# Performance work log

Hardware: AMD Instinct MI355X
Metric: run time of the kernel (lower is better)

The kernel has to match this reference:

```python
"""Hybrid interleaved decoder trunk (4 layers), causal.

Layer i uses token mixer (i mod 3): 0 = LongNet-style dilated sliding-window
attention with ALiBi, 1 = RWKV-7 time mixing, 2 = short gated convolution.
Every layer: x += mixer(rmsnorm(x)); x += convFFN(rmsnorm(x));
x += sigmoid(rmsnorm(x) @ Wg) * (p[i] @ Wp). One final RMSNorm.

Inputs:  x (BATCH, SEQ, D_MODEL), p (DEPTH, BATCH, SEQ, 256), parameters.
Output:  (BATCH, SEQ, D_MODEL).
"""
import jax, jax.numpy as jnp
from jax import lax

D_MODEL = 2048
BATCH = 4
SEQ = 2048
DEPTH = 4

N_MIXERS = 3
N_ATTN_LAYERS = (DEPTH + 2) // 3
N_RWKV_LAYERS = (DEPTH + 1) // 3
N_CONV_LAYERS = DEPTH // 3
PLE_DIM = 256
NORM_EPS = 1e-6
NEG_INF = -1e30

ATTN_GROUPS = ((128, 1), (512, 4), (2048, 16))
N_GROUPS = 3
ATTN_HEADS = 16
ATTN_HEAD_DIM = D_MODEL // ATTN_HEADS
ATTN_BLOCK = 128

RWKV_HEAD_SIZE = 64
RWKV_HEADS = D_MODEL // RWKV_HEAD_SIZE
RWKV_DECAY_LORA = 96
RWKV_A_LORA = 96
RWKV_GATE_LORA = 256
RWKV_GN_EPS = 6.4e-4

CONV_WIDTH = 3

D_FF = 5632
FFN_CONV_WIDTH = 3


def rms_norm(x, g):
    xf = x.astype(jnp.float32)
    y = xf * lax.rsqrt(jnp.mean(xf * xf, axis=-1, keepdims=True) + NORM_EPS)
    return (y * g.astype(jnp.float32)).astype(x.dtype)


def causal_dwconv(u, w):
    width = w.shape[0]
    s = u.shape[1]
    up = jnp.pad(u, ((0, 0), (width - 1, 0), (0, 0)))
    y = up[:, 0:s] * w[0]
    for j in range(1, width):
        y = y + up[:, j:j + s] * w[j]
    return y


def alibi_slopes():
    n = N_GROUPS * ATTN_HEADS
    idx = jnp.arange(1, n + 1, dtype=jnp.float32)
    return (2.0 ** (-8.0 * idx / n)).reshape(N_GROUPS, ATTN_HEADS)


def dilated_window_attention(q, k, v, window, dilation, slopes):
    """q,k,v: (B,S,H,E). Query t attends to keys t - j*dilation, j = 0..window//dilation.
    Keys are gathered by stride: position t = l*dilation + r lives in residue subsequence r,
    where the pattern is a causal sliding window of window//dilation steps (banded blocks).
    Returns out (B,S,H,E) and log-denominator lse (B,S,H)."""
    b, s, h, e = q.shape
    n_back = window // dilation
    L = s // dilation
    nb = -(-L // ATTN_BLOCK)
    Lp = nb * ATTN_BLOCK

    def to_blocks(t):
        t = t.reshape(b, L, dilation, h, e)
        t = jnp.pad(t, ((0, 0), (0, Lp - L), (0, 0), (0, 0), (0, 0)))
        return t.reshape(b, nb, ATTN_BLOCK, dilation, h, e)

    def with_prev(t):
        prev = jnp.pad(t, ((0, 0), (1, 0), (0, 0), (0, 0), (0, 0), (0, 0)))[:, :-1]
        return jnp.concatenate([prev, t], axis=2)

    qb = to_blocks(q)
    kw = with_prev(to_blocks(k))
    vw = with_prev(to_blocks(v))

    scale = ATTN_HEAD_DIM ** -0.5
    scores = jnp.einsum('bnqrhe,bnkrhe->bnrhqk', qb, kw,
                        preferred_element_type=jnp.float32) * scale
    qi = jnp.arange(ATTN_BLOCK)[:, None]
    kj = jnp.arange(2 * ATTN_BLOCK)[None, :]
    dist = qi + ATTN_BLOCK - kj
    first = (jnp.arange(nb) == 0)[:, None, None]
    valid = (dist >= 0) & (dist <= n_back) & jnp.logical_not(first & (kj < ATTN_BLOCK))
    bias = -(slopes.astype(jnp.float32)[:, None, None] * (dist * dilation).astype(jnp.float32)[None])
    scores = scores + bias[None, None, None]
    scores = jnp.where(valid[None, :, None, None], scores, NEG_INF)
    m = jnp.max(scores, axis=-1, keepdims=True)
    pr = jnp.exp(scores - m)
    denom = jnp.sum(pr, axis=-1, keepdims=True)
    out = jnp.einsum('bnrhqk,bnkrhe->bnqrhe', (pr / denom).astype(v.dtype), vw)
    lse = (m + jnp.log(denom))[..., 0]
    out = out.reshape(b, Lp, dilation, h, e)[:, :L].reshape(b, s, h, e)
    lse = lse.transpose(0, 1, 4, 2, 3).reshape(b, Lp, dilation, h)[:, :L].reshape(b, s, h)
    return out, lse


def attention_mixer(h, w_qkv, w_o, slopes):
    b, s, _ = h.shape
    qkv = (h @ w_qkv).reshape(b, s, N_GROUPS, 3, ATTN_HEADS, ATTN_HEAD_DIM)
    outs, lses = [], []
    for g, (window, dil) in enumerate(ATTN_GROUPS):
        o, l = dilated_window_attention(qkv[:, :, g, 0], qkv[:, :, g, 1], qkv[:, :, g, 2],
                                        window, dil, slopes[g])
        outs.append(o)
        lses.append(l)
    outs = jnp.stack(outs, 0)
    alpha = jax.nn.softmax(jnp.stack(lses, 0), axis=0)
    o = jnp.sum(alpha[..., None].astype(outs.dtype) * outs, axis=0)
    return o.reshape(b, s, ATTN_HEADS * ATTN_HEAD_DIM) @ w_o


def rwkv7_mixer(h, mu, w_rkv, w0, w_w1, w_w2, a0, w_a1, w_a2, w_g1, w_g2,
                k_k, k_a, r_k, ln_g, ln_b, w_o):
    b, s, d = h.shape
    H, N = RWKV_HEADS, RWKV_HEAD_SIZE
    xx = jnp.pad(h, ((0, 0), (1, 0), (0, 0)))[:, :-1] - h
    x_rkv = h[None] + xx[None] * mu[:3, None, None, :]
    xw = h + xx * mu[3]
    xa = h + xx * mu[4]
    xg = h + xx * mu[5]
    rkv = jnp.einsum('nbsd,nde->nbse', x_rkv, w_rkv)
    r, k, v = rkv[0], rkv[1], rkv[2]
    w_log = -jax.nn.softplus(-(w0 + jnp.tanh(xw @ w_w1) @ w_w2)) - 0.5
    a = jax.nn.sigmoid(a0 + (xa @ w_a1) @ w_a2)
    g = jax.nn.sigmoid(xg @ w_g1) @ w_g2

    kk = (k * k_k).reshape(b, s, H, N).astype(jnp.float32)
    kk = kk / jnp.maximum(jnp.sqrt(jnp.sum(kk * kk, axis=-1, keepdims=True)), 1e-12)
    k = k * (1 + (a - 1) * k_a)
    decay = jnp.exp(-jnp.exp(w_log.astype(jnp.float32)))

    rh = r.reshape(b, s, H, N)
    kh = k.reshape(b, s, H, N)
    vh = v.reshape(b, s, H, N)
    ah = a.reshape(b, s, H, N).astype(jnp.float32)

    def tm(t):
        return jnp.moveaxis(t.astype(jnp.float32), 1, 0)

    seq_in = (tm(rh), tm(decay.reshape(b, s, H, N)), tm(kh), tm(vh), tm(-kk), tm(kk * ah))

    def step(state, inp):
        r_t, w_t, k_t, v_t, a_t, b_t = inp
        sa = jnp.einsum('bhvk,bhk->bhv', state, a_t)
        state = (state * w_t[:, :, None, :] + sa[..., None] * b_t[:, :, None, :]
                 + v_t[..., None] * k_t[:, :, None, :])
        y_t = jnp.einsum('bhvk,bhk->bhv', state, r_t)
        return state, y_t

    state0 = jnp.zeros((b, H, N, N), jnp.float32)
    _, y = lax.scan(step, state0, seq_in)
    y = jnp.moveaxis(y, 0, 1)
    mean = jnp.mean(y, axis=-1, keepdims=True)
    var = jnp.mean(jnp.square(y - mean), axis=-1, keepdims=True)
    y = ((y - mean) * lax.rsqrt(var + RWKV_GN_EPS)).reshape(b, s, d)
    y = (y * ln_g.astype(jnp.float32) + ln_b.astype(jnp.float32)).astype(h.dtype)
    bonus = jnp.sum(rh * kh * r_k, axis=-1, keepdims=True) * vh
    y = y + bonus.reshape(b, s, d)
    return (y * g) @ w_o


def short_conv_mixer(h, w_in, conv_w, w_out):
    bcu = h @ w_in
    gate_b, gate_c, u = jnp.split(bcu, 3, axis=-1)
    y = causal_dwconv(gate_c * u, conv_w)
    return (gate_b * y) @ w_out


def conv_ffn(h, w_gu, conv_w, conv_b, w_down):
    gate, up = jnp.split(h @ w_gu, 2, axis=-1)
    gate = causal_dwconv(gate, conv_w) + conv_b
    return (jax.nn.silu(gate) * up) @ w_down


def setup_inputs(seed: int = 0) -> dict:
    key = jax.random.key(seed)
    ks = iter(jax.random.split(key, 64))
    f32 = jnp.float32
    D, F = D_MODEL, D_FF

    def nrm(shape, scale):
        return jax.random.normal(next(ks), shape, f32) * scale

    def gain(shape):
        return 1.0 + nrm(shape, 0.02)

    nA, nB, nC = N_ATTN_LAYERS, N_RWKV_LAYERS, N_CONV_LAYERS
    inp = {}
    inp['x'] = nrm((BATCH, SEQ, D), 1.0)
    inp['p'] = nrm((DEPTH, BATCH, SEQ, PLE_DIM), 1.0)
    inp['attn_norm'] = gain((nA, D))
    inp['attn_w_qkv'] = nrm((nA, D, N_GROUPS * 3 * ATTN_HEADS * ATTN_HEAD_DIM), D ** -0.5)
    inp['attn_w_o'] = nrm((nA, ATTN_HEADS * ATTN_HEAD_DIM, D), (ATTN_HEADS * ATTN_HEAD_DIM) ** -0.5)
    inp['rwkv_norm'] = gain((nB, D))
    inp['rwkv_mu'] = jax.random.uniform(next(ks), (nB, 6, D), f32)
    inp['rwkv_w_rkv'] = nrm((nB, 3, D, D), D ** -0.5)
    inp['rwkv_w0'] = jax.random.uniform(next(ks), (nB, D), f32, -6.0, -1.0)
    inp['rwkv_w_w1'] = nrm((nB, D, RWKV_DECAY_LORA), D ** -0.5)
    inp['rwkv_w_w2'] = nrm((nB, RWKV_DECAY_LORA, D), RWKV_DECAY_LORA ** -0.5)
    inp['rwkv_a0'] = nrm((nB, D), 0.1)
    inp['rwkv_w_a1'] = nrm((nB, D, RWKV_A_LORA), D ** -0.5)
    inp['rwkv_w_a2'] = nrm((nB, RWKV_A_LORA, D), RWKV_A_LORA ** -0.5)
    inp['rwkv_w_g1'] = nrm((nB, D, RWKV_GATE_LORA), D ** -0.5)
    inp['rwkv_w_g2'] = nrm((nB, RWKV_GATE_LORA, D), RWKV_GATE_LORA ** -0.5)
    inp['rwkv_k_k'] = 0.85 + nrm((nB, D), 0.02)
    inp['rwkv_k_a'] = 1.0 + nrm((nB, D), 0.02)
    inp['rwkv_r_k'] = nrm((nB, RWKV_HEADS, RWKV_HEAD_SIZE), 0.1)
    inp['rwkv_ln_g'] = gain((nB, D))
    inp['rwkv_ln_b'] = nrm((nB, D), 0.01)
    inp['rwkv_w_o'] = nrm((nB, D, D), D ** -0.5)
    inp['conv_norm'] = gain((nC, D))
    inp['conv_w_in'] = nrm((nC, D, 3 * D), D ** -0.5)
    inp['conv_w'] = nrm((nC, CONV_WIDTH, D), CONV_WIDTH ** -0.5)
    inp['conv_w_out'] = nrm((nC, D, D), D ** -0.5)
    inp['ffn_norm'] = gain((DEPTH, D))
    inp['ffn_w_gu'] = nrm((DEPTH, D, 2 * F), D ** -0.5)
    inp['ffn_conv_w'] = nrm((DEPTH, FFN_CONV_WIDTH, F), FFN_CONV_WIDTH ** -0.5)
    inp['ffn_conv_b'] = nrm((DEPTH, F), 0.01)
    inp['ffn_w_down'] = nrm((DEPTH, F, D), F ** -0.5)
    inp['ple_w_proj'] = nrm((DEPTH, PLE_DIM, D), PLE_DIM ** -0.5)
    inp['ple_norm'] = gain((DEPTH, D))
    inp['ple_w_gate'] = nrm((DEPTH, D, D), D ** -0.5)
    inp['final_norm'] = gain((D,))
    return inp


def reference(x, p, attn_norm, attn_w_qkv, attn_w_o,
              rwkv_norm, rwkv_mu, rwkv_w_rkv, rwkv_w0, rwkv_w_w1, rwkv_w_w2,
              rwkv_a0, rwkv_w_a1, rwkv_w_a2, rwkv_w_g1, rwkv_w_g2,
              rwkv_k_k, rwkv_k_a, rwkv_r_k, rwkv_ln_g, rwkv_ln_b, rwkv_w_o,
              conv_norm, conv_w_in, conv_w, conv_w_out,
              ffn_norm, ffn_w_gu, ffn_conv_w, ffn_conv_b, ffn_w_down,
              ple_w_proj, ple_norm, ple_w_gate, final_norm):
    slopes = alibi_slopes()
    for i in range(DEPTH):
        kind, j = i % N_MIXERS, i // N_MIXERS
        if kind == 0:
            h = rms_norm(x, attn_norm[j])
            x = x + attention_mixer(h, attn_w_qkv[j], attn_w_o[j], slopes)
        elif kind == 1:
            h = rms_norm(x, rwkv_norm[j])
            x = x + rwkv7_mixer(h, rwkv_mu[j], rwkv_w_rkv[j], rwkv_w0[j], rwkv_w_w1[j], rwkv_w_w2[j],
                                rwkv_a0[j], rwkv_w_a1[j], rwkv_w_a2[j], rwkv_w_g1[j], rwkv_w_g2[j],
                                rwkv_k_k[j], rwkv_k_a[j], rwkv_r_k[j], rwkv_ln_g[j], rwkv_ln_b[j],
                                rwkv_w_o[j])
        else:
            h = rms_norm(x, conv_norm[j])
            x = x + short_conv_mixer(h, conv_w_in[j], conv_w[j], conv_w_out[j])
        h = rms_norm(x, ffn_norm[i])
        x = x + conv_ffn(h, ffn_w_gu[i], ffn_conv_w[i], ffn_conv_b[i], ffn_w_down[i])
        gate = jax.nn.sigmoid(rms_norm(x, ple_norm[i]) @ ple_w_gate[i])
        x = x + gate * (p[i] @ ple_w_proj[i])
    return rms_norm(x, final_norm)
```

## Files before the change

### kernel.hip

```cpp
#include <hip/hip_runtime.h>
#include <cstdio>
#include <cstdint>
__device__ __forceinline__ int fresh_lane() { int l; asm volatile("v_mbcnt_lo_u32_b32 %0, -1, 0\n\tv_mbcnt_hi_u32_b32 %0, -1, %0" : "=v"(l)); return l; }
#ifndef PROBE_PH
#define PROBE_PH -1
#define PROBE_PH2 -1
#define PROBE_REPS 0
#endif
#ifndef MK_PER_PHASE
#define MK_PER_PHASE 0
#endif
namespace pg8 {
#define PG8_LAS __attribute__((address_space(3)))
typedef unsigned short bf16_t;
typedef short bf16x8 __attribute__((ext_vector_type(8)));
typedef float f32x4 __attribute__((ext_vector_type(4)));
typedef unsigned u32x4 __attribute__((ext_vector_type(4)));
constexpr int BM = 256, BK = 64, HALF = 128, HTB = HALF * BK * 2  , STAGE_BYTES = 8 * HTB, NXCD = 8, WGM = 8;

__host__ __device__ __forceinline__ int lds_byte(int r, int c) { const int st = (r >> 4) * 2 + (c >> 5), rr = r & 15, cc = c & 31, ob = rr * 64 + cc * 2; return st * 1024 + (ob ^ (((ob >> 9) & 1) << 5)); }
__host__ __device__ __forceinline__ void stage_rc(int b, int& R, int& C) { const int st = b / 1024, sb = b % 1024, swz = sb ^ (((sb >> 9) & 1) << 5); R = (st >> 1) * 16 + swz / 64; C = (st & 1) * 32 + (swz % 64) / 2; }
__host__ __device__ __forceinline__ int perm32(int rho) { const int n = rho >> 4, i = rho & 15; return 8 * (i >> 2) + 4 * n + (i & 3); }

struct Unit { int pm, pn; };
struct Gemm { const bf16_t* A; const bf16_t* Bt; int M, N, K; size_t a_stride; int grp, nsplit;
    __device__ __forceinline__ int asel(int pn) const { return pn < nsplit ? pn / grp : pn - nsplit + nsplit / grp; } };

struct StaticOrder {
    int nM, nN, nwg, G, c;
    __host__ __device__ void init(int M, int N, int G_, int c_) { nM = M / BM; nN = N / BM; nwg = nM * nN; G = G_; c = c_; }
    __host__ __device__ bool next(int i, Unit& u) const {
        const long L = (long)i * G + c; if (L >= nwg) return false;
        int wgid = (int)L; { const int q = nwg / NXCD, r = nwg % NXCD, xcd = wgid % NXCD, off = wgid / NXCD; wgid = (xcd < r ? xcd * (q + 1) : r * (q + 1) + (xcd - r) * q) + off; }
        const int nig = WGM * nN, gid = wgid / nig, fm = gid * WGM, gsz = (nM - fm) < WGM ? (nM - fm) : WGM;
        u.pm = fm + ((wgid % nig) % gsz); u.pn = (wgid % nig) / gsz; return true;
    }
    __device__ __forceinline__ void a_ready(const Unit&) const {}
    __device__ __forceinline__ void done(const Unit&) const {}
};

__device__ __forceinline__ unsigned cvt_pk_bf16(float lo, float hi) { unsigned r; asm volatile("v_cvt_pk_bf16_f32 %0, %1, %2" : "=v"(r) : "v"(lo), "v"(hi)); return r; }
typedef float f32x2 __attribute__((ext_vector_type(2)));
typedef unsigned u32x2 __attribute__((ext_vector_type(2)));
constexpr int DM = 2048;
constexpr int NPART = 32;
__device__ __forceinline__ float bf2f(unsigned short b) { return __uint_as_float(((unsigned)b) << 16); }
__device__ __forceinline__ float fast_sigmoid(float z) { return __builtin_amdgcn_rcpf(1.0f + __expf(-z)); }

__device__ __forceinline__ void rows_rstd(const float* ssq, int row0, int fq, float (&rs)[2][4]) {
#pragma unroll
    for (int ai = 0; ai < 2; ++ai)
#pragma unroll
        for (int m = 0; m < 4; ++m) { const f32x4* p = (const f32x4*)(ssq + (size_t)(row0 + ai * HALF + m * 16) * NPART + fq * 8); const f32x4 a = p[0], b = p[1];
            float s = ((a[0] + a[1]) + (a[2] + a[3])) + ((b[0] + b[1]) + (b[2] + b[3])); s += __shfl_xor(s, 16); s += __shfl_xor(s, 32);
            rs[ai][m] = __builtin_amdgcn_rsqf(s * (1.0f / (float)DM) + 1e-6f); }
}

template <bool SCALE> struct EpiScaleBf16 {
    static constexpr bool PERM = true, AFTER_DRAIN = false;
    bf16_t* O; int ldc; const float* ssq; int split_cols; size_t split_stride;
    __device__ __forceinline__ void operator()(const f32x4 (&acc)[2][2][4][2], const Unit& u, int wr, int wc, int fr, int fq) const {
        const int row0 = u.pm * BM + wr * 64 + fr; int colt = u.pn * BM; bf16_t* base = O;
        if (split_cols) { const int t = colt / split_cols; base += (size_t)t * split_stride; colt -= t * split_cols; }
        const int col0 = colt + wc * 32 + 8 * fq;
        float rs[2][4];
        if (SCALE) rows_rstd(ssq, row0, fq, rs);
#pragma unroll
        for (int ai = 0; ai < 2; ++ai)
#pragma unroll
            for (int m = 0; m < 4; ++m) { bf16_t* rowp = base + (size_t)(row0 + ai * HALF + m * 16) * ldc + col0; const float sc = SCALE ? rs[ai][m] : 1.0f;
#pragma unroll
                for (int bj = 0; bj < 2; ++bj) { const f32x4 v0 = acc[ai][bj][m][0] * sc, v1 = acc[ai][bj][m][1] * sc;
                    u32x4 w; w.x = cvt_pk_bf16(v0[0], v0[1]); w.y = cvt_pk_bf16(v0[2], v0[3]); w.z = cvt_pk_bf16(v1[0], v1[1]); w.w = cvt_pk_bf16(v1[2], v1[3]);
                    *(u32x4*)(rowp + bj * HALF) = w; } }
    }
};

#define EPI_STORE_X(v, o) do { *(f32x4*)(X + (o)) = (v); u32x2 w_; w_.x = cvt_pk_bf16((v)[0], (v)[1]); w_.y = cvt_pk_bf16((v)[2], (v)[3]); *(u32x2*)(XB + (o)) = w_; \
        ss += ((v)[0] * (v)[0] + (v)[1] * (v)[1]) + ((v)[2] * (v)[2] + (v)[3] * (v)[3]); } while (0)

struct EpiResid {
    static constexpr bool PERM = false, AFTER_DRAIN = false;
    const float* base; float* X; bf16_t* XB; float* SSQ;
    __device__ __forceinline__ void operator()(const f32x4 (&acc)[2][2][4][2], const Unit& u, int wr, int wc, int fr, int fq) const {
        const int row0 = u.pm * BM + wr * 64 + fr, col0 = u.pn * BM + wc * 32 + 4 * fq;
#pragma unroll
        for (int ai = 0; ai < 2; ++ai)
#pragma unroll
            for (int m = 0; m < 4; ++m) { const int r = row0 + ai * HALF + m * 16; const size_t off = (size_t)r * DM + col0; float ss = 0.f;
#pragma unroll
                for (int bj = 0; bj < 2; ++bj)
#pragma unroll
                    for (int n = 0; n < 2; ++n) { const size_t o = off + bj * HALF + n * 16; const f32x4 v = *(const f32x4*)(base + o) + acc[ai][bj][m][n]; EPI_STORE_X(v, o); }
                ss += __shfl_xor(ss, 16); ss += __shfl_xor(ss, 32);
                if (fq == 0) SSQ[(size_t)r * NPART + u.pn * 4 + wc] = ss;
                if (m & 1) asm volatile("" ::: "memory"); }
    }
};

struct EpiPle {
    static constexpr bool PERM = false, AFTER_DRAIN = false;
    const float* ssq; const float* base; const bf16_t* PP; float* X; bf16_t* XB; float* SSQ;
    __device__ __forceinline__ void operator()(const f32x4 (&acc)[2][2][4][2], const Unit& u, int wr, int wc, int fr, int fq) const {
        const int row0 = u.pm * BM + wr * 64 + fr, col0 = u.pn * BM + wc * 32 + 4 * fq;
        float rs[2][4]; rows_rstd(ssq, row0, fq, rs);
#pragma unroll
        for (int ai = 0; ai < 2; ++ai)
#pragma unroll
            for (int m = 0; m < 4; ++m) { const int r = row0 + ai * HALF + m * 16; const size_t off = (size_t)r * DM + col0; float ss = 0.f; const float sc = rs[ai][m];
#pragma unroll
                for (int bj = 0; bj < 2; ++bj)
#pragma unroll
                    for (int n = 0; n < 2; ++n) { const size_t o = off + bj * HALF + n * 16; const f32x4 xv = *(const f32x4*)(base + o); const u32x2 pw = *(const u32x2*)(PP + o); const f32x4 a = acc[ai][bj][m][n];
                        f32x4 v; v[0] = xv[0] + fast_sigmoid(a[0] * sc) * __uint_as_float(pw.x << 16); v[1] = xv[1] + fast_sigmoid(a[1] * sc) * __uint_as_float(pw.x & 0xffff0000u);
                        v[2] = xv[2] + fast_sigmoid(a[2] * sc) * __uint_as_float(pw.y << 16); v[3] = xv[3] + fast_sigmoid(a[3] * sc) * __uint_as_float(pw.y & 0xffff0000u);
                        EPI_STORE_X(v, o); }
                ss += __shfl_xor(ss, 16); ss += __shfl_xor(ss, 32);
                if (fq == 0) SSQ[(size_t)r * NPART + u.pn * 4 + wc] = ss;
                if (m & 1) asm volatile("" ::: "memory"); }
    }
};

struct EpiR1 {
    static constexpr bool PERM = false, AFTER_DRAIN = false;
    float* RKV; bf16_t* T1; int M;
    __device__ __forceinline__ void operator()(const f32x4 (&acc)[2][2][4][2], const Unit& u, int wr, int wc, int fr, int fq) const {
        const int row0 = u.pm * BM + wr * 64 + fr, cl0 = wc * 32 + 4 * fq;
        if (u.pn < 24) {
            float* O = RKV + (size_t)(u.pn >> 3) * M * DM + (u.pn & 7) * BM + cl0;
#pragma unroll
            for (int ai = 0; ai < 2; ++ai)
#pragma unroll
                for (int m = 0; m < 4; ++m) { float* rowp = O + (size_t)(row0 + ai * HALF + m * 16) * DM;
#pragma unroll
                    for (int bj = 0; bj < 2; ++bj)
#pragma unroll
                        for (int n = 0; n < 2; ++n) *(f32x4*)(rowp + bj * HALF + n * 16) = acc[ai][bj][m][n]; }
        } else {
            const int mode = u.pn - 24; bf16_t* O = T1 + (size_t)mode * M * 256 + cl0;
#pragma unroll
            for (int ai = 0; ai < 2; ++ai)
#pragma unroll
                for (int m = 0; m < 4; ++m) { bf16_t* rowp = O + (size_t)(row0 + ai * HALF + m * 16) * 256;
#pragma unroll
                    for (int bj = 0; bj < 2; ++bj)
#pragma unroll
                        for (int n = 0; n < 2; ++n) { f32x4 v = acc[ai][bj][m][n];
                            if (mode == 0) {
#pragma unroll
                                for (int j = 0; j < 4; ++j) v[j] = 1.0f - 2.0f * __builtin_amdgcn_rcpf(1.0f + __expf(2.0f * v[j])); }
                            else if (mode == 2) {
#pragma unroll
                                for (int j = 0; j < 4; ++j) v[j] = fast_sigmoid(v[j]); }
                            u32x2 w; w.x = cvt_pk_bf16(v[0], v[1]); w.y = cvt_pk_bf16(v[2], v[3]); *(u32x2*)(rowp + bj * HALF + n * 16) = w; } }
        }
    }
};

struct EpiR2 {
    static constexpr bool PERM = false, AFTER_DRAIN = false;
    float* WAG; const float* w0; const float* a0; int M;
    __device__ __forceinline__ void operator()(const f32x4 (&acc)[2][2][4][2], const Unit& u, int wr, int wc, int fr, int fq) const {
        const int row0 = u.pm * BM + wr * 64 + fr, which = u.pn >> 3, col0 = (u.pn & 7) * BM + wc * 32 + 4 * fq;
        float* O = WAG + (size_t)which * M * DM + col0;
        f32x4 bv[2][2];
#pragma unroll
        for (int bj = 0; bj < 2; ++bj)
#pragma unroll
            for (int n = 0; n < 2; ++n) bv[bj][n] = which == 0 ? *(const f32x4*)(w0 + col0 + bj * HALF + n * 16) : (which == 1 ? *(const f32x4*)(a0 + col0 + bj * HALF + n * 16) : (f32x4){0.f, 0.f, 0.f, 0.f});
#pragma unroll
        for (int ai = 0; ai < 2; ++ai)
#pragma unroll
            for (int m = 0; m < 4; ++m) { float* rowp = O + (size_t)(row0 + ai * HALF + m * 16) * DM;
#pragma unroll
                for (int bj = 0; bj < 2; ++bj)
#pragma unroll
                    for (int n = 0; n < 2; ++n) { f32x4 v = acc[ai][bj][m][n] + bv[bj][n];
                        if (which == 0) {
#pragma unroll
                            for (int j = 0; j < 4; ++j) v[j] = __expf(-0.6065306597126334f * fast_sigmoid(v[j])); }
                        else if (which == 1) {
#pragma unroll
                            for (int j = 0; j < 4; ++j) v[j] = fast_sigmoid(v[j]); }
                        *(f32x4*)(rowp + bj * HALF + n * 16) = v; } }
    }
};

template <class Epi, class Sched, bool ALIGN_EPI = false, bool SP2 = false>
__device__ __forceinline__ void gemm_phase(PG8_LAS unsigned char* lds, const Gemm g, const Sched& S, const Epi& E, const int wid  ) {
    const int lane = fresh_lane(), tid = wid * 64 + lane, wr = wid >> 2, wc = wid & 3, fr = lane & 15, fq = lane >> 4;
    const int K = g.K, nt = K / BK;
    unsigned voffA[2], voffB[2];
#pragma unroll
    for (int i = 0; i < 2; ++i) { int R, C; stage_rc(tid * 16 + i * 8192, R, C); const int Rb = Epi::PERM ? ((R & ~31) + perm32(R & 31)) : R;
        voffA[i] = (unsigned)(R * K + C) * 2u; voffB[i] = (unsigned)(Rb * K + C) * 2u; }
    const size_t kstep = (size_t)(BK * 2);
    const size_t hstep = (size_t)HALF * K * 2;
    const size_t tstep = 2 * hstep;
    const unsigned ldsw = (unsigned)wid * 1024u;
    const int aoff = lds_byte(wr * 64 + fr, fq * 8), boff = lds_byte(wc * 32 + fr, fq * 8);
#define PG8_SA(b, h) (((b) * 2 + (h)) * HTB)
#define PG8_SB(b, h) ((4 + (b) * 2 + (h)) * HTB)
#define PG8_STAGE(bufoff, gbase, voff) do { _Pragma("unroll") for (int _i = 0; _i < 2; ++_i) \
        __builtin_amdgcn_global_load_lds((const unsigned*)((const char*)(gbase) + (voff)[_i]), (PG8_LAS unsigned*)(lds + (bufoff) + ldsw + _i * 8192), 16, 0, 0); } while (0)
#define PG8_LDA(dst, b, h) do { _Pragma("unroll") for (int m = 0; m < 4; ++m) _Pragma("unroll") for (int k = 0; k < 2; ++k) dst[m][k] = *(const PG8_LAS bf16x8*)(lds + PG8_SA(b, h) + aoff + m * 2048 + k * 1024); } while (0)
#define PG8_LDB(dst, b, h) do { _Pragma("unroll") for (int n = 0; n < 2; ++n) _Pragma("unroll") for (int k = 0; k < 2; ++k) dst[n][k] = *(const PG8_LAS bf16x8*)(lds + PG8_SB(b, h) + boff + n * 2048 + k * 1024); } while (0)
#define PG8_MMA(ai, bj, At, Bt) do { __builtin_amdgcn_s_setprio(1); _Pragma("unroll") for (int m = 0; m < 4; ++m) _Pragma("unroll") for (int n = 0; n < 2; ++n) _Pragma("unroll") for (int k = 0; k < 2; ++k) \
        acc[ai][bj][m][n] = __builtin_amdgcn_mfma_f32_16x16x32_bf16(Bt[n][k], At[m][k], acc[ai][bj][m][n], 0, 0, 0); __builtin_amdgcn_s_setprio(0); } while (0)
#define PG8_WAIT_V(n) asm volatile("s_waitcnt vmcnt(" #n ")" ::: "memory")
#define PG8_WAIT_L(n) asm volatile("s_waitcnt lgkmcnt(" #n ")" ::: "memory")
#define PG8_BAR __builtin_amdgcn_s_barrier()
#define PG8_SCHED __builtin_amdgcn_sched_barrier(0)
    Unit cur, nxt; int ui = 0;
    if (!S.next(0, cur)) return;
    f32x4 acc[2][2][4][2];
#pragma unroll
    for (int a = 0; a < 2; ++a)
#pragma unroll
        for (int b = 0; b < 2; ++b)
#pragma unroll
            for (int m = 0; m < 4; ++m)
#pragma unroll
                for (int n = 0; n < 2; ++n) acc[a][b][m][n] = (f32x4){0.f, 0.f, 0.f, 0.f};
    bf16x8 At[4][2], B0[2][2], B1[2][2];
    const char* cA = (const char*)g.A + (size_t)g.asel(cur.pn) * g.a_stride + (size_t)cur.pm * tstep; const char* cB = (const char*)g.Bt + (size_t)cur.pn * tstep;
    S.a_ready(cur);
    if constexpr (SP2) {
        PG8_STAGE(PG8_SB(0, 0), cB, voffB); PG8_STAGE(PG8_SB(0, 1), cB + hstep, voffB); PG8_STAGE(PG8_SA(0, 0), cA, voffA); PG8_STAGE(PG8_SA(0, 1), cA + hstep, voffA);
        if (wr == 1) PG8_BAR;
        PG8_WAIT_V(2); PG8_BAR;
        PG8_STAGE(PG8_SB(1, 0), cB + kstep, voffB); PG8_STAGE(PG8_SA(1, 0), cA + kstep, voffA); PG8_STAGE(PG8_SB(1, 1), cB + hstep + kstep, voffB);
        PG8_WAIT_V(6); PG8_BAR;
    } else {
        PG8_STAGE(PG8_SB(0, 0), cB, voffB); PG8_STAGE(PG8_SA(0, 0), cA, voffA); PG8_STAGE(PG8_SB(0, 1), cB + hstep, voffB); PG8_STAGE(PG8_SA(0, 1), cA + hstep, voffA);
        if (wr == 1) PG8_BAR;
        PG8_WAIT_V(4); PG8_BAR;
        PG8_STAGE(PG8_SB(1, 0), cB + kstep, voffB); PG8_STAGE(PG8_SA(1, 0), cA + kstep, voffA); PG8_STAGE(PG8_SB(1, 1), cB + hstep + kstep, voffB);
        PG8_WAIT_V(6); PG8_BAR;
    }
    for (;;) {
        const bool has_next = S.next(ui + 1, nxt);
        const char* nA = has_next ? (const char*)g.A + (size_t)g.asel(nxt.pn) * g.a_stride + (size_t)nxt.pm * tstep : cA; const char* nB = has_next ? (const char*)g.Bt + (size_t)nxt.pn * tstep : cB;
        for (int t = 0; t < nt; t += 2) {
            const bool last = (t == nt - 2);
            const char* a1 = cA + (size_t)(t + 1) * kstep;
            const char* a2 = last ? nA : cA + (size_t)(t + 2) * kstep; const char* b2 = last ? nB : cB + (size_t)(t + 2) * kstep;
            const char* a3 = a2 + kstep; const char* b3 = b2 + kstep;
            if (last && has_next) S.a_ready(nxt);
            if constexpr (SP2) {
            PG8_LDB(B0, 0, 0); PG8_LDB(B1, 0, 1); PG8_SCHED; PG8_LDA(At, 0, 0); PG8_STAGE(PG8_SA(1, 1), a1 + hstep, voffA);
            PG8_WAIT_V(8); PG8_WAIT_L(0); PG8_BAR; PG8_MMA(0, 0, At, B0); PG8_MMA(0, 1, At, B1); PG8_BAR; PG8_SCHED;
            PG8_LDA(At, 0, 1); PG8_STAGE(PG8_SB(0, 0), b2, voffB); PG8_STAGE(PG8_SB(0, 1), b2 + hstep, voffB); PG8_STAGE(PG8_SA(0, 0), a2, voffA);
            PG8_WAIT_V(8); PG8_WAIT_L(0); PG8_BAR; PG8_MMA(1, 0, At, B0); PG8_MMA(1, 1, At, B1); PG8_BAR; PG8_SCHED;
            PG8_LDB(B0, 1, 0); PG8_LDB(B1, 1, 1); PG8_SCHED; PG8_LDA(At, 1, 0); PG8_STAGE(PG8_SA(0, 1), a2 + hstep, voffA);
            PG8_WAIT_V(8); PG8_WAIT_L(0); PG8_BAR; PG8_MMA(0, 0, At, B0); PG8_MMA(0, 1, At, B1); PG8_BAR; PG8_SCHED;
            PG8_LDA(At, 1, 1); PG8_STAGE(PG8_SB(1, 0), b3, voffB); PG8_STAGE(PG8_SB(1, 1), b3 + hstep, voffB); PG8_STAGE(PG8_SA(1, 0), a3, voffA);
            PG8_WAIT_V(8); PG8_WAIT_L(0); PG8_BAR; PG8_MMA(1, 0, At, B0); PG8_MMA(1, 1, At, B1); PG8_BAR; PG8_SCHED;
            } else {
            PG8_LDB(B0, 0, 0); PG8_SCHED; PG8_LDA(At, 0, 0); PG8_STAGE(PG8_SA(1, 1), a1 + hstep, voffA);
            PG8_WAIT_L(8); PG8_BAR; PG8_WAIT_L(0); PG8_MMA(0, 0, At, B0); PG8_BAR; PG8_SCHED;
            PG8_LDB(B1, 0, 1); PG8_STAGE(PG8_SB(0, 0), b2, voffB);
            PG8_BAR; PG8_WAIT_L(0); PG8_MMA(0, 1, At, B1); PG8_BAR;
            PG8_LDA(At, 0, 1); PG8_STAGE(PG8_SA(0, 0), a2, voffA);
            PG8_BAR; PG8_WAIT_L(0); PG8_MMA(1, 0, At, B0); PG8_BAR; PG8_SCHED;
            PG8_STAGE(PG8_SB(0, 1), b2 + hstep, voffB);
            PG8_WAIT_V(6); PG8_BAR; PG8_MMA(1, 1, At, B1); PG8_BAR;
            PG8_LDB(B0, 1, 0); PG8_SCHED; PG8_LDA(At, 1, 0); PG8_STAGE(PG8_SA(0, 1), a2 + hstep, voffA);
            PG8_WAIT_L(8); PG8_BAR; PG8_WAIT_L(0); PG8_MMA(0, 0, At, B0); PG8_BAR; PG8_SCHED;
            PG8_LDB(B1, 1, 1); PG8_STAGE(PG8_SB(1, 0), b3, voffB);
            PG8_BAR; PG8_WAIT_L(0); PG8_MMA(0, 1, At, B1); PG8_BAR;
            PG8_LDA(At, 1, 1); PG8_STAGE(PG8_SA(1, 0), a3, voffA);
            PG8_BAR; PG8_WAIT_L(0); PG8_MMA(1, 0, At, B0); PG8_BAR; PG8_SCHED;
            PG8_STAGE(PG8_SB(1, 1), b3 + hstep, voffB);
            PG8_WAIT_V(6); PG8_BAR; PG8_MMA(1, 1, At, B1); PG8_BAR;
            }
        }
        if constexpr (ALIGN_EPI) { if (wr == 0) PG8_BAR; }
        if constexpr (!Epi::AFTER_DRAIN) { const int l2 = fresh_lane(); E(acc, cur, wr, wc, l2 & 15, l2 >> 4); S.done(cur); }
        if (!has_next) break;
#pragma unroll
        for (int a = 0; a < 2; ++a)
#pragma unroll
            for (int b = 0; b < 2; ++b)
#pragma unroll
                for (int m = 0; m < 4; ++m)
#pragma unroll
                    for (int n = 0; n < 2; ++n) acc[a][b][m][n] = (f32x4){0.f, 0.f, 0.f, 0.f};
        cur = nxt; cA = nA; cB = nB; ++ui;
        if constexpr (ALIGN_EPI) { if (wr == 1) PG8_BAR; }
    }
    PG8_WAIT_V(0);
    if constexpr (!ALIGN_EPI) { if (wr == 0) PG8_BAR; }
    PG8_BAR;
    if constexpr (Epi::AFTER_DRAIN) { E.fused(acc, cur, wr, wc, fr, fq, lds, wid, lane); S.done(cur); }
#undef PG8_SA
#undef PG8_SB
#undef PG8_STAGE
#undef PG8_LDA
#undef PG8_LDB
#undef PG8_MMA
#undef PG8_WAIT_V
#undef PG8_WAIT_L
#undef PG8_BAR
#undef PG8_SCHED
}
}

constexpr int NB = 4, SEQ = 2048, D = 2048, M = NB * SEQ, DEPTH = 4, PLE = 256, FF = 5632, NQKV = 18432;
constexpr int NWAVES = 8, NTHR = 512;
constexpr size_t MiB = 1ull << 20;
constexpr size_t WS_CTL = 0, CTL_ZERO_BYTES = 1 * MiB;
constexpr size_t WS_WQKV = 1 * MiB;
constexpr size_t WS_WAO = 145 * MiB;
constexpr size_t WS_WR1 = 161 * MiB;
constexpr size_t WS_WR2 = 188 * MiB;
constexpr size_t WS_WRO = 191 * MiB;
constexpr size_t WS_WCIN = 199 * MiB;
constexpr size_t WS_WCOUT = 223 * MiB;
constexpr size_t WS_WGU = 231 * MiB;
constexpr size_t WS_WDN = 407 * MiB;
constexpr size_t WS_WPG = 495 * MiB;
constexpr size_t WS_WPP = 527 * MiB;
constexpr size_t WS_XB = 531 * MiB;
constexpr size_t WS_SSQ = 595 * MiB;
constexpr size_t WS_PB = 597 * MiB;
constexpr size_t WS_PPO = 613 * MiB;
constexpr size_t WS_MO = 741 * MiB;
constexpr size_t WS_SCR = 773 * MiB;
constexpr size_t WS_END = 1233 * MiB;
constexpr size_t SC_QKV = 0, SC_O12 = 288 * MiB, SC_LSE = 352 * MiB;
constexpr size_t SC_GU = 0, SC_ACT = 176 * MiB;
constexpr size_t SC_MIX = 0, SC_WAG = 0, SC_RKV = 192 * MiB, SC_T1 = 384 * MiB, SC_Y = 396 * MiB;
constexpr size_t SC_BCU = 0;
constexpr int CW_BAR = 4096;

constexpr int RING_BYTES = 131072, MISC_OFF = RING_BYTES + 320, LDS_BYTES = 147456;

#define GAS __attribute__((address_space(1)))
#define LAS __attribute__((address_space(3)))
typedef unsigned short bf16;
typedef unsigned v4u __attribute__((ext_vector_type(4)));
typedef unsigned v2u __attribute__((ext_vector_type(2)));
typedef float f32x4 __attribute__((ext_vector_type(4)));
typedef float f32x16 __attribute__((ext_vector_type(16)));
typedef short bf16x8 __attribute__((ext_vector_type(8)));
typedef short s16x4 __attribute__((ext_vector_type(4)));
#define LDS_WAIT() asm volatile("s_waitcnt lgkmcnt(0)" ::: "memory")
__device__ __forceinline__ unsigned f2bf(float f) { unsigned u = __builtin_bit_cast(unsigned, f); return (u + 0x7fffu + ((u >> 16) & 1u)) >> 16; }
__device__ __forceinline__ unsigned pk2(float lo, float hi) { return f2bf(lo) | (f2bf(hi) << 16); }
__device__ __forceinline__ float bfl(unsigned w) { return __uint_as_float(w << 16); }
__device__ __forceinline__ float bfh(unsigned w) { return __uint_as_float(w & 0xffff0000u); }
__device__ __forceinline__ float wave_sum(float v) {
#pragma unroll
    for (int o = 1; o < 64; o <<= 1) v += __shfl_xor(v, o);
    return v;
}
template <int CTRL> __device__ __forceinline__ float dpp_f(float x) { return __int_as_float(__builtin_amdgcn_update_dpp(0, __float_as_int(x), CTRL, 0xF, 0xF, true)); }
__device__ __forceinline__ float red8(float x) { x += dpp_f<0xB1>(x); x += dpp_f<0x4E>(x); x += dpp_f<0x141>(x); return x; }
__device__ __forceinline__ float red16(float x) { x = red8(x); x += dpp_f<0x140>(x); return x; }

#define XB_TMO      128
#define XB_XCNT(j)  (256  + 64 * (j))
#define XB_XSUB(j)  (1280 + 64 * (j))
#define XB_XGEN(j)  (2304 + 64 * (j))
#define XB_TOP      3328
#define XB_TOPGEN   3392
#define XCD_BAR_WORDS 3456
#define XB_SPIN_CAP (1u << 18)

__device__ __forceinline__ unsigned xb_ld(unsigned* p)              { return __hip_atomic_load(p, __ATOMIC_RELAXED, __HIP_MEMORY_SCOPE_AGENT); }
__device__ __forceinline__ unsigned xb_add(unsigned* p, unsigned v) { return __hip_atomic_fetch_add(p, v, __ATOMIC_RELAXED, __HIP_MEMORY_SCOPE_AGENT); }
__device__ __forceinline__ unsigned xb_xcc_id() { return (unsigned)__builtin_amdgcn_s_getreg((3 << 11) | 20) & 0xFu; }
#define XB_SPIN(cond, bar) do { unsigned _sp = 0; while (cond) { __builtin_amdgcn_s_sleep(1); \
    if ((++_sp & 255u) == 0u) { if (xb_ld(&(bar)[XB_TMO])) break; if (_sp > XB_SPIN_CAP) { atomicAdd(&(bar)[XB_TMO], 1u); break; } } } } while (0)

struct XcdBarrier {
    unsigned* bar; unsigned x;
    volatile LAS unsigned* st;
};

__device__ __forceinline__ XcdBarrier xcd_barrier_post(unsigned* bar, volatile LAS unsigned* st) {
    XcdBarrier b; b.bar = bar; b.x = xb_xcc_id(); b.st = st;
    if (threadIdx.x == 0) (void)xb_add(&bar[XB_XCNT(b.x)], 1u);
    return b;
}
__device__ __forceinline__ void xcd_barrier_complete(unsigned* bar, unsigned x, unsigned& nloc, unsigned& nx) {
    const unsigned G = gridDim.x * gridDim.y * gridDim.z;
    unsigned sum, cnt, mine, sp = 0u;
    for (;;) {
        sum = 0u; cnt = 0u; mine = 0u;
#pragma unroll
        for (unsigned j = 0; j < 16; ++j) { const unsigned c = xb_ld(&bar[XB_XCNT(j)]); sum += c; cnt += (c > 0u) ? 1u : 0u; mine = (j == x) ? c : mine; }
        if (sum == G) break;
        __builtin_amdgcn_s_sleep(1);
        if ((++sp & 255u) == 0u) { if (xb_ld(&bar[XB_TMO])) break; if (sp > XB_SPIN_CAP) { atomicAdd(&bar[XB_TMO], 1u); break; } }
    }
    nloc = mine > 0u ? mine : 1u; nx = cnt > 0u ? cnt : 1u;
}

__device__ __forceinline__ void xcd_barrier(const XcdBarrier& b) {
    asm volatile("s_waitcnt vmcnt(0)" ::: "memory");
    __syncthreads();
    if (threadIdx.x == 0) {
        unsigned* bar = b.bar;
        __builtin_amdgcn_s_waitcnt(0);
        unsigned nloc = b.st[0], nx = b.st[1];
        if (nloc == 0u) { xcd_barrier_complete(bar, b.x, nloc, nx); b.st[0] = nloc; b.st[1] = nx; }
        const unsigned old = xb_add(&bar[XB_XSUB(b.x)], 1u);
        const unsigned gen = old / nloc;
        if (old + 1u == (gen + 1u) * nloc) {
            __builtin_amdgcn_fence(__ATOMIC_RELEASE, "agent");
            asm volatile("s_waitcnt vmcnt(0)" ::: "memory");
            const unsigned og = xb_add(&bar[XB_TOP], 1u);
            const unsigned tg = og / nx;
            if (og + 1u == (tg + 1u) * nx) xb_add(&bar[XB_TOPGEN], 1u);
            else XB_SPIN(xb_ld(&bar[XB_TOPGEN]) == tg, bar);
            __builtin_amdgcn_fence(__ATOMIC_ACQUIRE, "agent");
            xb_add(&bar[XB_XGEN(b.x)], 1u);
            asm volatile("s_waitcnt vmcnt(0)" ::: "memory");
        } else {
            XB_SPIN(xb_ld(&bar[XB_XGEN(b.x)]) == gen, bar);
            __builtin_amdgcn_fence(__ATOMIC_ACQUIRE, "agent");
            asm volatile("s_waitcnt vmcnt(0)" ::: "memory");
        }
    }
    __syncthreads();
}


struct Params { const float* in[35]; float* out; unsigned char* wsp; int lo, hi; };
struct Frame {
    LAS unsigned char* lds;
    int tid, lane;
    int wave;
    int vcu, G;
    __device__ __forceinline__ void ids() { lane = fresh_lane(); tid = wave * 64 + lane; }
};
constexpr int PTR_OFF = RING_BYTES + 1024;
__device__ __forceinline__ const float* in_ptr(const Frame& F, int idx) {
    const LAS unsigned* p = (const LAS unsigned*)(F.lds + PTR_OFF) + 2 * idx; const unsigned lo = __builtin_amdgcn_readfirstlane(p[0]), hi = __builtin_amdgcn_readfirstlane(p[1]);
    return (const float*)(const GAS float*)(size_t)(((unsigned long long)hi << 32) | lo); }
#define T_OUT 35
#define T_WS 36
enum { I_X = 0, I_P, I_ATTN_NORM, I_ATTN_WQKV, I_ATTN_WO, I_RWKV_NORM, I_RWKV_MU, I_RWKV_WRKV, I_RWKV_W0, I_RWKV_WW1, I_RWKV_WW2, I_RWKV_A0, I_RWKV_WA1, I_RWKV_WA2, I_RWKV_WG1, I_RWKV_WG2,
       I_RWKV_KK, I_RWKV_KA, I_RWKV_RK, I_RWKV_LNG, I_RWKV_LNB, I_RWKV_WO, I_CONV_NORM, I_CONV_WIN, I_CONV_W, I_CONV_WOUT, I_FFN_NORM, I_FFN_WGU, I_FFN_CONVW, I_FFN_CONVB, I_FFN_WDOWN,
       I_PLE_WPROJ, I_PLE_NORM, I_PLE_WGATE, I_FINAL_NORM };

struct MatI { int in_idx; long long src_off; int gain_idx; int gain_off; long long dst_off; int K, N, Kp, Np; };
#define MAT(ii, so, gi, go, dof, K_, N_, Kp_, Np_) { ii, (long long)(so), gi, go, (long long)(dof), K_, N_, Kp_, Np_ }
__device__ const MatI kMats[] = {
    MAT(I_ATTN_WQKV, 0, I_ATTN_NORM, 0, WS_WQKV, D, NQKV, D, NQKV),
    MAT(I_ATTN_WQKV, (long long)D * NQKV, I_ATTN_NORM, D, WS_WQKV + 72 * MiB, D, NQKV, D, NQKV),
    MAT(I_ATTN_WO, 0, -1, 0, WS_WAO, D, D, D, D),
    MAT(I_ATTN_WO, (long long)D * D, -1, 0, WS_WAO + 8 * MiB, D, D, D, D),
    MAT(I_RWKV_WRKV, 0, -1, 0, WS_WR1, D, D, D, D),
    MAT(I_RWKV_WRKV, (long long)D * D, -1, 0, WS_WR1 + (size_t)2048 * D * 2, D, D, D, D),
    MAT(I_RWKV_WRKV, 2ll * D * D, -1, 0, WS_WR1 + (size_t)4096 * D * 2, D, D, D, D),
    MAT(I_RWKV_WW1, 0, -1, 0, WS_WR1 + (size_t)6144 * D * 2, D, 96, D, 256),
    MAT(I_RWKV_WA1, 0, -1, 0, WS_WR1 + (size_t)6400 * D * 2, D, 96, D, 256),
    MAT(I_RWKV_WG1, 0, -1, 0, WS_WR1 + (size_t)6656 * D * 2, D, 256, D, 256),
    MAT(I_RWKV_WW2, 0, -1, 0, WS_WR2, 96, D, 256, D),
    MAT(I_RWKV_WA2, 0, -1, 0, WS_WR2 + (size_t)2048 * 256 * 2, 96, D, 256, D),
    MAT(I_RWKV_WG2, 0, -1, 0, WS_WR2 + (size_t)4096 * 256 * 2, 256, D, 256, D),
    MAT(I_RWKV_WO, 0, -1, 0, WS_WRO, D, D, D, D),
    MAT(I_CONV_WIN, 0, I_CONV_NORM, 0, WS_WCIN, D, 3 * D, D, 3 * D),
    MAT(I_CONV_WOUT, 0, -1, 0, WS_WCOUT, D, D, D, D),
    MAT(I_FFN_WGU, 0ll * D * 2 * FF, I_FFN_NORM, 0 * D, WS_WGU + 0 * 44 * MiB, D, 2 * FF, D, 2 * FF),
    MAT(I_FFN_WGU, 1ll * D * 2 * FF, I_FFN_NORM, 1 * D, WS_WGU + 1 * 44 * MiB, D, 2 * FF, D, 2 * FF),
    MAT(I_FFN_WGU, 2ll * D * 2 * FF, I_FFN_NORM, 2 * D, WS_WGU + 2 * 44 * MiB, D, 2 * FF, D, 2 * FF),
    MAT(I_FFN_WGU, 3ll * D * 2 * FF, I_FFN_NORM, 3 * D, WS_WGU + 3 * 44 * MiB, D, 2 * FF, D, 2 * FF),
    MAT(I_FFN_WDOWN, 0ll * FF * D, -1, 0, WS_WDN + 0 * 22 * MiB, FF, D, FF, D),
    MAT(I_FFN_WDOWN, 1ll * FF * D, -1, 0, WS_WDN + 1 * 22 * MiB, FF, D, FF, D),
    MAT(I_FFN_WDOWN, 2ll * FF * D, -1, 0, WS_WDN + 2 * 22 * MiB, FF, D, FF, D),
    MAT(I_FFN_WDOWN, 3ll * FF * D, -1, 0, WS_WDN + 3 * 22 * MiB, FF, D, FF, D),
    MAT(I_PLE_WGATE, 0ll * D * D, I_PLE_NORM, 0 * D, WS_WPG + 0 * 8 * MiB, D, D, D, D),
    MAT(I_PLE_WGATE, 1ll * D * D, I_PLE_NORM, 1 * D, WS_WPG + 1 * 8 * MiB, D, D, D, D),
    MAT(I_PLE_WGATE, 2ll * D * D, I_PLE_NORM, 2 * D, WS_WPG + 2 * 8 * MiB, D, D, D, D),
    MAT(I_PLE_WGATE, 3ll * D * D, I_PLE_NORM, 3 * D, WS_WPG + 3 * 8 * MiB, D, D, D, D),
    MAT(I_PLE_WPROJ, 0ll * PLE * D, -1, 0, WS_WPP + 0 * MiB, PLE, D, PLE, D),
    MAT(I_PLE_WPROJ, 1ll * PLE * D, -1, 0, WS_WPP + 1 * MiB, PLE, D, PLE, D),
    MAT(I_PLE_WPROJ, 2ll * PLE * D, -1, 0, WS_WPP + 2 * MiB, PLE, D, PLE, D),
    MAT(I_PLE_WPROJ, 3ll * PLE * D, -1, 0, WS_WPP + 3 * MiB, PLE, D, PLE, D),
};
constexpr int NMAT = sizeof(kMats) / sizeof(kMats[0]);

__device__ __forceinline__ void conv_item(const float* W, const float* gain, int K, int N, int Kp, int Np, bf16* WT, LAS float* scr, int item, int lane) {
    const int nblk = Np / 64, kb = item / nblk, nb = item % nblk, k0 = 64 * kb, n0 = 64 * nb;
    const int kr = lane >> 3, n4 = lane & 7;
    f32x4 v[2][8];
#pragma unroll
    for (int hf = 0; hf < 2; ++hf)
#pragma unroll
        for (int i = 0; i < 8; ++i) { const int k = k0 + 8 * i + kr, n = n0 + 32 * hf + 4 * n4;
            v[hf][i] = (k < K && n < N) ? *(const GAS f32x4*)(W + (size_t)k * N + n) : (f32x4){0.f, 0.f, 0.f, 0.f}; }
    if (gain) {
#pragma unroll
        for (int i = 0; i < 8; ++i) { const int k = k0 + 8 * i + kr; const float g = k < K ? gain[k] : 0.f; v[0][i] *= g; v[1][i] *= g; } }
    const int c = lane & 7;
#pragma unroll
    for (int hf = 0; hf < 2; ++hf) {
#pragma unroll
        for (int i = 0; i < 8; ++i) { LAS float* d = scr + (8 * i + kr) * 33 + 4 * n4; d[0] = v[hf][i][0]; d[1] = v[hf][i][1]; d[2] = v[hf][i][2]; d[3] = v[hf][i][3]; }
        LDS_WAIT(); asm volatile("" ::: "memory");
#pragma unroll
        for (int j = 0; j < 4; ++j) { const int nn = (lane >> 3) + 8 * j; const LAS float* sp = scr + (8 * c) * 33 + nn;
            v4u o; o.x = pk2(sp[0 * 33], sp[1 * 33]); o.y = pk2(sp[2 * 33], sp[3 * 33]); o.z = pk2(sp[4 * 33], sp[5 * 33]); o.w = pk2(sp[6 * 33], sp[7 * 33]);
            *(GAS v4u*)(WT + (size_t)(n0 + 32 * hf + nn) * Kp + k0 + 8 * c) = o; }
        LDS_WAIT(); asm volatile("" ::: "memory");
    }
}

__device__ __forceinline__ void p_prologue(Frame& F) {
    F.ids();
    unsigned char* const ws_ = (unsigned char*)in_ptr(F, T_WS);
    LAS float* scr = (LAS float*)(F.lds + F.wave * 16384);
    const int gw = F.vcu * NWAVES + F.wave, NGW = F.G * NWAVES;
    int it = gw, base = 0;
    for (int mi = 0; mi < NMAT; ++mi) {
        const MatI mt = kMats[mi]; const int cnt = (mt.Kp / 64) * (mt.Np / 64);
        const float* src = in_ptr(F, mt.in_idx) + mt.src_off; const float* gain = mt.gain_idx >= 0 ? in_ptr(F, mt.gain_idx) + mt.gain_off : nullptr; bf16* dst = (bf16*)(ws_ + mt.dst_off);
        while (it < base + cnt) { conv_item(src, gain, mt.K, mt.N, mt.Kp, mt.Np, dst, scr, it - base, F.lane); it += NGW; }
        base += cnt;
    }
    const float* x = in_ptr(F, I_X); bf16* xb = (bf16*)(ws_ + WS_XB); float* ssq = (float*)(ws_ + WS_SSQ);
    for (int m = gw; m < M; m += NGW) {
        const GAS f32x4* xr = (const GAS f32x4*)(x + (size_t)m * D) + F.lane; GAS v2u* o8 = (GAS v2u*)(xb + (size_t)m * D) + F.lane; float s = 0.f;
#pragma unroll
        for (int j = 0; j < 8; ++j) { const f32x4 v = xr[64 * j]; s += (v[0] * v[0] + v[1] * v[1]) + (v[2] * v[2] + v[3] * v[3]); v2u w; w.x = pk2(v[0], v[1]); w.y = pk2(v[2], v[3]); o8[64 * j] = w; }
        s = wave_sum(s);
        if (F.lane < 32) ssq[(size_t)m * 32 + F.lane] = F.lane == 0 ? s : 0.f;
    }
    const GAS f32x4* p4 = (const GAS f32x4*)in_ptr(F, I_P); GAS v2u* pb = (GAS v2u*)(ws_ + WS_PB);
    for (size_t i = (size_t)F.vcu * NTHR + F.tid; i < (size_t)DEPTH * M * PLE / 4; i += (size_t)F.G * NTHR) { const f32x4 v = p4[i]; v2u w; w.x = pk2(v[0], v[1]); w.y = pk2(v[2], v[3]); pb[i] = w; }
}

__device__ __forceinline__ int tokrow(int b, int v, int Lsh) { return b * SEQ + ((v & ((1 << Lsh) - 1)) << (11 - Lsh)) + (v >> Lsh); }
template <int OFF> __device__ __forceinline__ s16x4 tr_read(unsigned a) { s16x4 r; asm volatile("ds_read_b64_tr_b16 %0, %1 offset:%2" : "=&v"(r) : "v"(a), "i"(OFF) : "memory"); return r; }
constexpr int VROW = 320;

template <bool COMBINE>
__device__ __forceinline__ void attn_phase(Frame& F, const bf16* QKV, bf16* O12, float* LSE, bf16* MO) {
    F.ids();
    const unsigned ldsb = (unsigned)(size_t)F.lds;
    const int nunits = COMBINE ? NB * 16 * 8 : NB * 2 * 16 * 8;
    for (int u = F.vcu; u < nunits; u += F.G) {
        F.ids();
        const int lane = F.lane, ql = lane & 31, hh = lane >> 5;
        const int qblk = u & 7, h = (u >> 3) & 15, rest = u >> 7;
        const int gg = COMBINE ? 0 : 1 + (rest & 1), b = COMBINE ? rest : (rest >> 1);
        const int Lsh = gg == 0 ? 11 : (gg == 1 ? 9 : 7);
        const int q0 = qblk * 256, cs0 = (q0 >> Lsh) << Lsh, kv0 = (q0 - 128) > cs0 ? (q0 - 128) : cs0;
        const bf16* Qp = QKV + (size_t)gg * 6144 + h * 128; const bf16* Kp = Qp + 2048; const bf16* Vp = Qp + 4096;
        __syncthreads();
        for (int i = F.tid; i < (q0 + 256 - kv0) * 16; i += NTHR) { const int v = kv0 + (i >> 4), ch = i & 15;
            const v4u val = *(const GAS v4u*)(Vp + (size_t)tokrow(b, v, Lsh) * NQKV + ch * 8);
            *(LAS v4u*)(F.lds + (v - (q0 - 128)) * VROW + ch * 16) = val; }
        __syncthreads();
        const int qw0 = q0 + 32 * F.wave, cs = (qw0 >> Lsh) << Lsh;
        const int qrow = tokrow(b, qw0 + ql, Lsh);
        bf16x8 qf[8];
#pragma unroll
        for (int s = 0; s < 8; ++s) qf[s] = *(const GAS bf16x8*)(Qp + (size_t)qrow * NQKV + 16 * s + 8 * hh);
        f32x16 S[5];
#define LOADK(dst, kb_) do { const int ks_ = qw0 - 128 + 32 * (kb_); if (ks_ >= cs) { const bf16* kp_ = Kp + (size_t)tokrow(b, ks_ + ql, Lsh) * NQKV + 8 * hh; \
        _Pragma("unroll") for (int s_ = 0; s_ < 8; ++s_) dst[s_] = *(const GAS bf16x8*)(kp_ + 16 * s_); } } while (0)
#define QKBLK(kf_, kb_) do { _Pragma("unroll") for (int r_ = 0; r_ < 16; ++r_) S[kb_][r_] = 0.f; \
        if ((qw0 - 128 + 32 * (kb_)) >= cs) { _Pragma("unroll") for (int s_ = 0; s_ < 8; ++s_) S[kb_] = __builtin_amdgcn_mfma_f32_32x32x16_bf16(kf_[s_], qf[s_], S[kb_], 0, 0, 0); } \
        __builtin_amdgcn_sched_barrier(0); } while (0)
        {
            bf16x8 ka[8], kbf[8];
#pragma unroll
            for (int s_ = 0; s_ < 8; ++s_) { ka[s_] = (bf16x8){0, 0, 0, 0, 0, 0, 0, 0}; kbf[s_] = ka[s_]; }
            LOADK(ka, 0); __builtin_amdgcn_sched_barrier(0);
            LOADK(kbf, 1); QKBLK(ka, 0);
            LOADK(ka, 2); QKBLK(kbf, 1);
            LOADK(kbf, 3); QKBLK(ka, 2);
            LOADK(ka, 4); QKBLK(kbf, 3);
            QKBLK(ka, 4);
        }
#undef LOADK
#undef QKBLK
        const float c1 = 0.08838834764831845f * 1.4426950408889634f;
        const float sl2 = exp2f(-8.0f * (float)(gg * 16 + h + 1) / 48.0f) * (float)(1 << (11 - Lsh)) * 1.4426950408889634f;
        const float lb = -sl2 * (float)(ql - 4 * hh);
        float mx = -3.0e38f;
#pragma unroll
        for (int kb = 0; kb < 5; ++kb) { const bool live = (qw0 - 128 + 32 * kb) >= cs;
#pragma unroll
            for (int r = 0; r < 16; ++r) { const int cr = (r & 3) + 8 * (r >> 2);
                float sc = S[kb][r] * c1 + (sl2 * (float)(cr - 128 + 32 * kb) + lb);
                if (kb == 0) sc = (cr + 4 * hh >= ql) ? sc : -1.0e30f;
                if (kb == 4) sc = (cr + 4 * hh <= ql) ? sc : -1.0e30f;
                sc = live ? sc : -1.0e30f;
                S[kb][r] = sc; mx = fmaxf(mx, sc); } }
        mx = fmaxf(mx, __shfl_xor(mx, 32));
        float l = 0.f;
#pragma unroll
        for (int kb = 0; kb < 5; ++kb)
#pragma unroll
            for (int r = 0; r < 16; ++r) { const float p = __builtin_amdgcn_exp2f(S[kb][r] - mx); S[kb][r] = p; l += p; }
        l += __shfl_xor(l, 32);
        f32x16 o[4];
#pragma unroll
        for (int c = 0; c < 4; ++c)
#pragma unroll
            for (int r = 0; r < 16; ++r) o[c][r] = 0.f;
        const unsigned va0 = ldsb + (unsigned)((4 * hh + ((lane & 15) >> 2)) * VROW + (16 * ((lane >> 4) & 1) + 4 * (lane & 3)) * 2);
#pragma unroll
        for (int kb = 0; kb < 5; ++kb) {
            if ((qw0 - 128 + 32 * kb) >= cs) {
#pragma unroll
                for (int s = 0; s < 2; ++s) {
                    const unsigned va = va0 + (unsigned)((32 * F.wave + 32 * kb + 16 * s) * VROW);
                    const s16x4 l0 = tr_read<0>(va), h0 = tr_read<8 * VROW>(va), l1 = tr_read<64>(va), h1 = tr_read<64 + 8 * VROW>(va);
                    const s16x4 l2 = tr_read<128>(va), h2 = tr_read<128 + 8 * VROW>(va), l3 = tr_read<192>(va), h3 = tr_read<192 + 8 * VROW>(va);
                    v4u pw; pw.x = pg8::cvt_pk_bf16(S[kb][8 * s + 0], S[kb][8 * s + 1]); pw.y = pg8::cvt_pk_bf16(S[kb][8 * s + 2], S[kb][8 * s + 3]);
                    pw.z = pg8::cvt_pk_bf16(S[kb][8 * s + 4], S[kb][8 * s + 5]); pw.w = pg8::cvt_pk_bf16(S[kb][8 * s + 6], S[kb][8 * s + 7]);
                    const bf16x8 pb = __builtin_bit_cast(bf16x8, pw);
                    asm volatile("s_waitcnt lgkmcnt(0)" ::: "memory"); __builtin_amdgcn_sched_barrier(0);
#define PKV(L, H) (bf16x8){L[0], L[1], L[2], L[3], H[0], H[1], H[2], H[3]}
                    o[0] = __builtin_amdgcn_mfma_f32_32x32x16_bf16(PKV(l0, h0), pb, o[0], 0, 0, 0);
                    o[1] = __builtin_amdgcn_mfma_f32_32x32x16_bf16(PKV(l1, h1), pb, o[1], 0, 0, 0);
                    o[2] = __builtin_amdgcn_mfma_f32_32x32x16_bf16(PKV(l2, h2), pb, o[2], 0, 0, 0);
                    o[3] = __builtin_amdgcn_mfma_f32_32x32x16_bf16(PKV(l3, h3), pb, o[3], 0, 0, 0);
#undef PKV
                }
            }
        }
        const float inv = 1.0f / l, lse0 = mx + __builtin_amdgcn_logf(l);
        if (!COMBINE) {
            bf16* orow = O12 + (size_t)(gg - 1) * M * D + (size_t)qrow * D + h * 128 + 4 * hh;
#pragma unroll
            for (int c = 0; c < 4; ++c)
#pragma unroll
                for (int g4 = 0; g4 < 4; ++g4) { v2u w; w.x = pg8::cvt_pk_bf16(o[c][4 * g4] * inv, o[c][4 * g4 + 1] * inv); w.y = pg8::cvt_pk_bf16(o[c][4 * g4 + 2] * inv, o[c][4 * g4 + 3] * inv);
                    *(GAS v2u*)(orow + 32 * c + 8 * g4) = w; }
            if (hh == 0) LSE[(size_t)(gg - 1) * M * 16 + (size_t)qrow * 16 + h] = lse0;
        } else {
            const float l1 = LSE[(size_t)qrow * 16 + h], l2 = LSE[(size_t)M * 16 + (size_t)qrow * 16 + h];
            const float mm = fmaxf(lse0, fmaxf(l1, l2));
            const float e0 = __builtin_amdgcn_exp2f(lse0 - mm), e1 = __builtin_amdgcn_exp2f(l1 - mm), e2 = __builtin_amdgcn_exp2f(l2 - mm);
            const float rd = 1.0f / (e0 + e1 + e2), w0 = e0 * inv * rd, w1 = e1 * rd, w2 = e2 * rd;
            const bf16* o1p = O12 + (size_t)qrow * D + h * 128 + 4 * hh; const bf16* o2p = o1p + (size_t)M * D;
            bf16* orow = MO + (size_t)qrow * D + h * 128 + 4 * hh;
#pragma unroll
            for (int c = 0; c < 4; ++c)
#pragma unroll
                for (int g4 = 0; g4 < 4; ++g4) { const v2u a = *(const GAS v2u*)(o1p + 32 * c + 8 * g4), bq = *(const GAS v2u*)(o2p + 32 * c + 8 * g4);
                    const float r0 = w0 * o[c][4 * g4] + w1 * bfl(a.x) + w2 * bfl(bq.x), r1 = w0 * o[c][4 * g4 + 1] + w1 * bfh(a.x) + w2 * bfh(bq.x);
                    const float r2 = w0 * o[c][4 * g4 + 2] + w1 * bfl(a.y) + w2 * bfl(bq.y), r3 = w0 * o[c][4 * g4 + 3] + w1 * bfh(a.y) + w2 * bfh(bq.y);
                    v2u w; w.x = pg8::cvt_pk_bf16(r0, r1); w.y = pg8::cvt_pk_bf16(r2, r3); *(GAS v2u*)(orow + 32 * c + 8 * g4) = w; }
        }
    }
    __syncthreads();
}

__device__ __forceinline__ void unpack8(const v4u w, float (&f)[8]) { f[0] = bfl(w.x); f[1] = bfh(w.x); f[2] = bfl(w.y); f[3] = bfh(w.y); f[4] = bfl(w.z); f[5] = bfh(w.z); f[6] = bfl(w.w); f[7] = bfh(w.w); }
__device__ __forceinline__ v4u pack8(const float (&f)[8]) { v4u w; w.x = pk2(f[0], f[1]); w.y = pk2(f[2], f[3]); w.z = pk2(f[4], f[5]); w.w = pk2(f[6], f[7]); return w; }
__device__ __forceinline__ void ffn_act_phase(Frame& F, const bf16* GU, bf16* ACT, const float* cw, const float* cb) {
    F.ids();
    constexpr int C8 = FF / 8;
    const size_t total = (size_t)(M / 4) * C8;
    for (size_t i = (size_t)F.vcu * NTHR + F.tid; i < total; i += (size_t)F.G * NTHR) {
        const int rg = (int)(i / C8), c8 = (int)(i % C8), r0 = rg * 4, t0 = r0 & (SEQ - 1), c = c8 * 8;
        float w0[8], w1[8], w2[8], bb[8];
#pragma unroll
        for (int j = 0; j < 8; ++j) { w0[j] = cw[c + j]; w1[j] = cw[FF + c + j]; w2[j] = cw[2 * FF + c + j]; bb[j] = cb[c + j]; }
        float g[6][8];
#pragma unroll
        for (int k = 0; k < 6; ++k) { const int t = t0 - 2 + k;
            if (t >= 0) unpack8(*(const GAS v4u*)(GU + (size_t)(r0 - 2 + k) * (2 * FF) + c), g[k]);
            else {
#pragma unroll
                for (int j = 0; j < 8; ++j) g[k][j] = 0.f; } }
#pragma unroll
        for (int k = 0; k < 4; ++k) { float up[8], o[8]; unpack8(*(const GAS v4u*)(GU + (size_t)(r0 + k) * (2 * FF) + FF + c), up);
#pragma unroll
            for (int j = 0; j < 8; ++j) { const float z = w0[j] * g[k][j] + w1[j] * g[k + 1][j] + w2[j] * g[k + 2][j] + bb[j]; o[j] = z * pg8::fast_sigmoid(z) * up[j]; }
            *(GAS v4u*)(ACT + (size_t)(r0 + k) * FF + c) = pack8(o); }
    }
}
__device__ __forceinline__ void conv_mix_phase(Frame& F, const bf16* BCU, bf16* Z, const float* cw) {
    F.ids();
    constexpr int C8 = D / 8;
    const size_t total = (size_t)(M / 4) * C8;
    for (size_t i = (size_t)F.vcu * NTHR + F.tid; i < total; i += (size_t)F.G * NTHR) {
        const int rg = (int)(i / C8), c8 = (int)(i % C8), r0 = rg * 4, t0 = r0 & (SEQ - 1), c = c8 * 8;
        float w0[8], w1[8], w2[8];
#pragma unroll
        for (int j = 0; j < 8; ++j) { w0[j] = cw[c + j]; w1[j] = cw[D + c + j]; w2[j] = cw[2 * D + c + j]; }
        float cu[6][8];
#pragma unroll
        for (int k = 0; k < 6; ++k) { const int t = t0 - 2 + k;
            if (t >= 0) { float a[8], b2[8]; const bf16* rp = BCU + (size_t)(r0 - 2 + k) * (3 * D) + c; unpack8(*(const GAS v4u*)(rp + D), a); unpack8(*(const GAS v4u*)(rp + 2 * D), b2);
#pragma unroll
                for (int j = 0; j < 8; ++j) cu[k][j] = a[j] * b2[j]; }
            else {
#pragma unroll
                for (int j = 0; j < 8; ++j) cu[k][j] = 0.f; } }
#pragma unroll
        for (int k = 0; k < 4; ++k) { float gb[8], o[8]; unpack8(*(const GAS v4u*)(BCU + (size_t)(r0 + k) * (3 * D) + c), gb);
#pragma unroll
            for (int j = 0; j < 8; ++j) o[j] = gb[j] * (w0[j] * cu[k][j] + w1[j] * cu[k + 1][j] + w2[j] * cu[k + 2][j]);
            *(GAS v4u*)(Z + (size_t)(r0 + k) * D + c) = pack8(o); }
    }
}

__device__ __forceinline__ void rwkv_mix_phase(Frame& F, const float* X, const float* ssq, const float* gn, const float* mu, bf16* MIX) {
    F.ids();
    const int gw = F.vcu * NWAVES + F.wave, NGW = F.G * NWAVES, lane = F.lane;
    for (int m = gw; m < M; m += NGW) {
        const int t = m & (SEQ - 1);
        float s1 = lane < 32 ? ssq[(size_t)m * 32 + lane] : 0.f, s0 = (lane < 32 && t > 0) ? ssq[(size_t)(m - 1) * 32 + lane] : 0.f;
        s1 = wave_sum(s1); s0 = wave_sum(s0);
        const float r1 = __builtin_amdgcn_rsqf(s1 * (1.0f / D) + 1e-6f), r0 = t > 0 ? __builtin_amdgcn_rsqf(s0 * (1.0f / D) + 1e-6f) : 0.f;
        const GAS f32x4* x1 = (const GAS f32x4*)(X + (size_t)m * D) + lane; const GAS f32x4* x0 = (const GAS f32x4*)(X + (size_t)(t > 0 ? m - 1 : m) * D) + lane;
        const GAS f32x4* g4 = (const GAS f32x4*)gn + lane; const GAS f32x4* mu4 = (const GAS f32x4*)mu + lane;
#pragma unroll 2
        for (int j = 0; j < 8; ++j) { const f32x4 gv = g4[64 * j]; const f32x4 hv = x1[64 * j] * gv * r1, hp = x0[64 * j] * gv * r0, xx = hp - hv;
#pragma unroll
            for (int i = 0; i < 6; ++i) { const f32x4 o = hv + xx * mu4[i * (D / 4) + 64 * j]; v2u w; w.x = pk2(o[0], o[1]); w.y = pk2(o[2], o[3]);
                *((GAS v2u*)(MIX + (size_t)i * M * D + (size_t)m * D) + lane + 64 * j) = w; } }
    }
}

constexpr int SC_T = 32, SC_ARR = SC_T * 64 * 4, SC_BUF = 5 * SC_ARR + SC_T * 32 * 4, SC_YOFF = 2 * SC_BUF, SC_YB = SC_T * 32 * 4;
__device__ __forceinline__ void rwkv_scan_phase(Frame& F, const float* RKV, const float* WAG, const float* k_k, const float* k_a, float* Y) {
    F.ids();
    const int tid = F.tid, lane = F.lane, wave = F.wave;
    for (int item = F.vcu; item < NB * 32 * 2; item += F.G) {
        const int half = item & 1, h = (item >> 1) & 31, b = item >> 6;
        const size_t gbase = (size_t)b * SEQ * D + h * 64;
        __syncthreads();
        if (wave >= 4) {
            const int st = tid - 256, ts = st >> 4, c4 = st & 15;
            const f32x4 kkc = *(const GAS f32x4*)(k_k + h * 64 + 4 * c4), kac = *(const GAS f32x4*)(k_a + h * 64 + 4 * c4);
            for (int ci = -1; ci < SEQ / SC_T; ++ci) {
                if (ci >= 1) {
                    const int t = st >> 3, v4 = st & 7; const LAS float* yb = (const LAS float*)(F.lds + SC_YOFF + ((ci - 1) & 1) * SC_YB);
                    *(GAS f32x4*)(Y + gbase + (size_t)((ci - 1) * SC_T + t) * D + 32 * half + 4 * v4) = *(const LAS f32x4*)(yb + t * 32 + 4 * v4);
                }
                if (ci + 1 < SEQ / SC_T) {
                    LAS unsigned char* bp = F.lds + ((ci + 1) & 1) * SC_BUF;
#pragma unroll
                    for (int ps = 0; ps < 2; ++ps) { const int tt = ts + 16 * ps; const size_t go = gbase + (size_t)((ci + 1) * SC_T + tt) * D + 4 * c4;
                        const f32x4 r4 = *(const GAS f32x4*)(RKV + go), k4 = *(const GAS f32x4*)(RKV + (size_t)M * D + go), v4 = *(const GAS f32x4*)(RKV + 2 * (size_t)M * D + go);
                        const f32x4 w4 = *(const GAS f32x4*)(WAG + go), a4 = *(const GAS f32x4*)(WAG + (size_t)M * D + go);
                        const f32x4 kr = k4 * kkc; float n2 = (kr[0] * kr[0] + kr[1] * kr[1]) + (kr[2] * kr[2] + kr[3] * kr[3]); n2 = red16(n2);
                        const float rn = 1.0f / fmaxf(sqrtf(n2), 1e-12f); const f32x4 kk = kr * rn;
                        const f32x4 kn = k4 * (1.0f + (a4 - 1.0f) * kac);
                        const int lo = tt * 64 + 4 * c4;
                        *(LAS f32x4*)(bp + 0 * SC_ARR + lo * 4) = r4; *(LAS f32x4*)(bp + 1 * SC_ARR + lo * 4) = w4; *(LAS f32x4*)(bp + 2 * SC_ARR + lo * 4) = kn;
                        *(LAS f32x4*)(bp + 3 * SC_ARR + lo * 4) = -kk; *(LAS f32x4*)(bp + 4 * SC_ARR + lo * 4) = kk * a4;
                        if ((c4 >> 3) == half) *(LAS f32x4*)(bp + 5 * SC_ARR + (tt * 32 + 4 * (c4 & 7)) * 4) = v4; }
                }
                __syncthreads();
            }
            {   const int ci = SEQ / SC_T; const int t = st >> 3, v4 = st & 7; const LAS float* yb = (const LAS float*)(F.lds + SC_YOFF + ((ci - 1) & 1) * SC_YB);
                *(GAS f32x4*)(Y + gbase + (size_t)((ci - 1) * SC_T + t) * D + 32 * half + 4 * v4) = *(const LAS f32x4*)(yb + t * 32 + 4 * v4); }
        } else {
            const int row = lane >> 3, kg = lane & 7, vr = 8 * wave + row;
            typedef float f32x2 __attribute__((ext_vector_type(2)));
            f32x2 s[4];
#pragma unroll
            for (int i = 0; i < 4; ++i) s[i] = (f32x2){0.f, 0.f};
            __syncthreads();
            for (int ci = 0; ci < SEQ / SC_T; ++ci) {
                const LAS unsigned char* bp = F.lds + (ci & 1) * SC_BUF; LAS float* yb = (LAS float*)(F.lds + SC_YOFF + (ci & 1) * SC_YB);
#define SC_LOAD(R_, W_, K_, A_, B_, V_, t_) do { const int lo_ = ((t_) * 64 + 8 * kg) * 4; \
                    const f32x4 ra_ = *(const LAS f32x4*)(bp + 0 * SC_ARR + lo_), rb_ = *(const LAS f32x4*)(bp + 0 * SC_ARR + lo_ + 16); \
                    const f32x4 wa_ = *(const LAS f32x4*)(bp + 1 * SC_ARR + lo_), wb_ = *(const LAS f32x4*)(bp + 1 * SC_ARR + lo_ + 16); \
                    const f32x4 ka_ = *(const LAS f32x4*)(bp + 2 * SC_ARR + lo_), kb_ = *(const LAS f32x4*)(bp + 2 * SC_ARR + lo_ + 16); \
                    const f32x4 aa_ = *(const LAS f32x4*)(bp + 3 * SC_ARR + lo_), ab_ = *(const LAS f32x4*)(bp + 3 * SC_ARR + lo_ + 16); \
                    const f32x4 ba_ = *(const LAS f32x4*)(bp + 4 * SC_ARR + lo_), bb_ = *(const LAS f32x4*)(bp + 4 * SC_ARR + lo_ + 16); \
                    V_ = *(const LAS float*)(bp + 5 * SC_ARR + ((t_) * 32 + vr) * 4); \
                    R_[0] = (f32x2){ra_[0], ra_[1]}; R_[1] = (f32x2){ra_[2], ra_[3]}; R_[2] = (f32x2){rb_[0], rb_[1]}; R_[3] = (f32x2){rb_[2], rb_[3]}; \
                    W_[0] = (f32x2){wa_[0], wa_[1]}; W_[1] = (f32x2){wa_[2], wa_[3]}; W_[2] = (f32x2){wb_[0], wb_[1]}; W_[3] = (f32x2){wb_[2], wb_[3]}; \
                    K_[0] = (f32x2){ka_[0], ka_[1]}; K_[1] = (f32x2){ka_[2], ka_[3]}; K_[2] = (f32x2){kb_[0], kb_[1]}; K_[3] = (f32x2){kb_[2], kb_[3]}; \
                    A_[0] = (f32x2){aa_[0], aa_[1]}; A_[1] = (f32x2){aa_[2], aa_[3]}; A_[2] = (f32x2){ab_[0], ab_[1]}; A_[3] = (f32x2){ab_[2], ab_[3]}; \
                    B_[0] = (f32x2){ba_[0], ba_[1]}; B_[1] = (f32x2){ba_[2], ba_[3]}; B_[2] = (f32x2){bb_[0], bb_[1]}; B_[3] = (f32x2){bb_[2], bb_[3]}; } while (0)
#define SC_STEP(R_, W_, K_, A_, B_, V_, t_) do { \
                    f32x2 q0_ = s[0] * A_[0], q1_ = s[1] * A_[1]; q0_ = s[2] * A_[2] + q0_; q1_ = s[3] * A_[3] + q1_; q0_ = q0_ + q1_; \
                    float sa_ = red8(q0_[0] + q0_[1]); \
                    const f32x2 vv_ = (f32x2){V_, V_}; \
                    f32x2 p0_ = s[0] * W_[0] + vv_ * K_[0], p1_ = s[1] * W_[1] + vv_ * K_[1], p2_ = s[2] * W_[2] + vv_ * K_[2], p3_ = s[3] * W_[3] + vv_ * K_[3]; \
                    const f32x2 sv_ = (f32x2){sa_, sa_}; \
                    s[0] = sv_ * B_[0] + p0_; s[1] = sv_ * B_[1] + p1_; s[2] = sv_ * B_[2] + p2_; s[3] = sv_ * B_[3] + p3_; \
                    f32x2 y0_ = s[0] * R_[0], y1_ = s[1] * R_[1]; y0_ = s[2] * R_[2] + y0_; y1_ = s[3] * R_[3] + y1_; y0_ = y0_ + y1_; \
                    const float y_ = red8(y0_[0] + y0_[1]); \
                    if (kg == 0) yb[(t_) * 32 + vr] = y_; } while (0)
                f32x2 r0[4], w0[4], k0[4], a0[4], b0[4], r1[4], w1[4], k1[4], a1[4], b1[4]; float v0, v1;
                SC_LOAD(r0, w0, k0, a0, b0, v0, 0);
#pragma unroll
                for (int t = 0; t < SC_T; t += 2) {
                    SC_LOAD(r1, w1, k1, a1, b1, v1, t + 1);
                    SC_STEP(r0, w0, k0, a0, b0, v0, t);
                    if (t + 2 < SC_T) SC_LOAD(r0, w0, k0, a0, b0, v0, t + 2);
                    SC_STEP(r1, w1, k1, a1, b1, v1, t + 1);
                }
#undef SC_LOAD
#undef SC_STEP
                __syncthreads();
            }
        }
    }
    __syncthreads();
}

__device__ __forceinline__ void rwkv_post_phase(Frame& F, const float* Y, const float* RKV, const float* WAG, const float* k_a, const float* r_k, const float* ln_g, const float* ln_b, bf16* MO) {
    F.ids();
    const int gw = F.vcu * NWAVES + F.wave, NGW = F.G * NWAVES, lane = F.lane;
    for (int it = gw; it < M * 32; it += NGW) {
        const int row = it >> 5, h = it & 31, c = h * 64 + lane; const size_t o = (size_t)row * D + c;
        const float y = Y[o], r = RKV[o], k = RKV[(size_t)M * D + o], v = RKV[2 * (size_t)M * D + o], a = WAG[(size_t)M * D + o], g = WAG[2 * (size_t)M * D + o];
        const float mean = wave_sum(y) * (1.0f / 64.0f), dy = y - mean, var = wave_sum(dy * dy) * (1.0f / 64.0f);
        const float yn = dy * __builtin_amdgcn_rsqf(var + 6.4e-4f) * ln_g[c] + ln_b[c];
        const float kn = k * (1.0f + (a - 1.0f) * k_a[c]);
        const float bonus = wave_sum(r * kn * r_k[c]) * v;
        MO[o] = (bf16)f2bf((yn + bonus) * g);
    }
}

__device__ __forceinline__ void final_norm_phase(Frame& F, float* X, const float* gn) {
    F.ids();
    const int gw = F.vcu * NWAVES + F.wave, NGW = F.G * NWAVES, lane = F.lane;
    for (int m = gw; m < M; m += NGW) {
        GAS f32x4* xr = (GAS f32x4*)(X + (size_t)m * D) + lane; const GAS f32x4* g4 = (const GAS f32x4*)gn + lane;
        f32x4 v[8]; float s = 0.f;
#pragma unroll
        for (int j = 0; j < 8; ++j) { v[j] = xr[64 * j]; s += (v[j][0] * v[j][0] + v[j][1] * v[j][1]) + (v[j][2] * v[j][2] + v[j][3] * v[j][3]); }
        const float rs = __builtin_amdgcn_rsqf(wave_sum(s) * (1.0f / D) + 1e-6f);
#pragma unroll
        for (int j = 0; j < 8; ++j) xr[64 * j] = v[j] * rs * g4[64 * j];
    }
}

constexpr int NPH = 43;
__host__ __device__ constexpr bool phase_used(int ph) {
    if (ph < 2 || ph == NPH - 1) return true;
    const int L = (ph - 2) / 10, s = (ph - 2) % 10, kind = L % 3;
    if (s >= 6) return true;
    return kind == 0 ? s < 4 : (kind == 1 ? true : s < 3);
}

#define IN(k) (lo <= (k) && (k) < hi)
#if MK_PER_PHASE
#define SEAM(k) do { } while (0)
#else
#define SEAM(k) do { if ((k) + 1 < hi) { XcdBarrier b_; b_.bar = (unsigned*)(ws + WS_CTL) + CW_BAR; b_.x = xb_xcc_id(); b_.st = (volatile LAS unsigned*)(F.lds + MISC_OFF) + 8; xcd_barrier(b_); } } while (0)
#endif
#define ws ((unsigned char*)in_ptr(F, T_WS))
#define XO ((float*)in_ptr(F, T_OUT))
#define INP(i) in_ptr(F, (i))
#define MO ((bf16*)(ws + WS_MO))
#define scr (ws + WS_SCR)
template <int L> __device__ __forceinline__ void layer_phases(Frame& F, const int lo, const int hi, const XcdBarrier& bar, const int bid) {
    constexpr int pb = 2 + 10 * L, kind = L % 3, j = L / 3, ver = 3 * L;
#define xcur ((L == 0) ? INP(I_X) : (const float*)XO)
#define XB0 ((bf16*)(ws + WS_XB))
#define SQ0 ((float*)(ws + WS_SSQ))
#define XBV(v) (XB0 + (size_t)((v) & 1) * M * D)
#define SQV(v) (SQ0 + (size_t)((v) & 1) * M * 32)
#define Wout ((const bf16*)(ws + (kind == 0 ? WS_WAO + (size_t)j * 8 * MiB : (kind == 1 ? WS_WRO : WS_WCOUT))))
    if constexpr (kind == 0) {
#define QKV ((bf16*)(scr + SC_QKV))
#define O12 ((bf16*)(scr + SC_O12))
#define LSE ((float*)(scr + SC_LSE))
        if (IN(pb + 0)) {
            pg8::Gemm g{XBV(ver), (const bf16*)(ws + WS_WQKV + (size_t)j * 72 * MiB), M, NQKV, D, 0, 1 << 30, 1 << 30};
            pg8::StaticOrder S; S.init(M, NQKV, F.G, bid);
            pg8::EpiScaleBf16<true> E{QKV, NQKV, SQV(ver), 0, 0};
            pg8::gemm_phase<pg8::EpiScaleBf16<true>, pg8::StaticOrder, true, true>(F.lds, g, S, E, F.wave);
            SEAM(pb + 0);
        }
        if (IN(pb + 1)) { attn_phase<false>(F, QKV, O12, LSE, MO); SEAM(pb + 1); }
        if (IN(pb + 2)) { attn_phase<true>(F, QKV, O12, LSE, MO); SEAM(pb + 2); }
    } else if constexpr (kind == 1) {
#define MIX ((bf16*)(scr + SC_MIX))
#define WAG ((float*)(scr + SC_WAG))
#define RKV ((float*)(scr + SC_RKV))
#define T1 ((bf16*)(scr + SC_T1))
#define YB ((float*)(scr + SC_Y))
        if (IN(pb + 0)) { rwkv_mix_phase(F, xcur, SQV(ver), INP(I_RWKV_NORM) + (size_t)j * D, INP(I_RWKV_MU) + (size_t)j * 6 * D, MIX); SEAM(pb + 0); }
        if (IN(pb + 1)) {
            pg8::Gemm g{MIX, (const bf16*)(ws + WS_WR1), M, 6912, D, (size_t)M * D * 2, 8, 24};
            pg8::StaticOrder S; S.init(M, 6912, F.G, bid);
            pg8::EpiR1 E{RKV, T1, M};
            pg8::gemm_phase<pg8::EpiR1, pg8::StaticOrder, true, true>(F.lds, g, S, E, F.wave);
            SEAM(pb + 1);
        }
        if (IN(pb + 2)) {
            pg8::Gemm g{T1, (const bf16*)(ws + WS_WR2), M, 3 * D, 256, (size_t)M * 256 * 2, 8, 1 << 30};
            pg8::StaticOrder S; S.init(M, 3 * D, F.G, bid);
            pg8::EpiR2 E{WAG, INP(I_RWKV_W0) + (size_t)j * D, INP(I_RWKV_A0) + (size_t)j * D, M};
            pg8::gemm_phase<pg8::EpiR2, pg8::StaticOrder, true, true>(F.lds, g, S, E, F.wave);
            SEAM(pb + 2);
        }
        if (IN(pb + 3)) { rwkv_scan_phase(F, RKV, WAG, INP(I_RWKV_KK) + (size_t)j * D, INP(I_RWKV_KA) + (size_t)j * D, YB); SEAM(pb + 3); }
        if (IN(pb + 4)) { rwkv_post_phase(F, YB, RKV, WAG, INP(I_RWKV_KA) + (size_t)j * D, INP(I_RWKV_RK) + (size_t)j * D, INP(I_RWKV_LNG) + (size_t)j * D, INP(I_RWKV_LNB) + (size_t)j * D, MO); SEAM(pb + 4); }
    } else {
#define BCU ((bf16*)(scr + SC_BCU))
        if (IN(pb + 0)) {
            pg8::Gemm g{XBV(ver), (const bf16*)(ws + WS_WCIN), M, 3 * D, D, 0, 1 << 30, 1 << 30};
            pg8::StaticOrder S; S.init(M, 3 * D, F.G, bid);
            pg8::EpiScaleBf16<true> E{BCU, 3 * D, SQV(ver), 0, 0};
            pg8::gemm_phase<pg8::EpiScaleBf16<true>, pg8::StaticOrder, true, true>(F.lds, g, S, E, F.wave);
            SEAM(pb + 0);
        }
        if (IN(pb + 1)) { conv_mix_phase(F, BCU, MO, INP(I_CONV_W) + (size_t)j * 3 * D); SEAM(pb + 1); }
    }
    constexpr int ps_out = pb + (kind == 0 ? 3 : (kind == 1 ? 5 : 2));
    if (IN(ps_out)) {
        pg8::Gemm g{MO, Wout, M, D, D, 0, 1 << 30, 1 << 30};
        pg8::StaticOrder S; S.init(M, D, F.G, bid);
        pg8::EpiResid E{xcur, XO, XBV(ver + 1), SQV(ver + 1)};
        pg8::gemm_phase<pg8::EpiResid, pg8::StaticOrder, true, true>(F.lds, g, S, E, F.wave);
        SEAM(ps_out);
    }
#define GU ((bf16*)(scr + SC_GU))
#define ACT ((bf16*)(scr + SC_ACT))
    if (IN(pb + 6)) {
        pg8::Gemm g{XBV(ver + 1), (const bf16*)(ws + WS_WGU + (size_t)L * 44 * MiB), M, 2 * FF, D, 0, 1 << 30, 1 << 30};
        pg8::StaticOrder S; S.init(M, 2 * FF, F.G, bid);
        pg8::EpiScaleBf16<true> E{GU, 2 * FF, SQV(ver + 1), 0, 0};
        pg8::gemm_phase<pg8::EpiScaleBf16<true>, pg8::StaticOrder, true, true>(F.lds, g, S, E, F.wave);
        SEAM(pb + 6);
    }
    if (IN(pb + 7)) { ffn_act_phase(F, GU, ACT, INP(I_FFN_CONVW) + (size_t)L * 3 * FF, INP(I_FFN_CONVB) + (size_t)L * FF); SEAM(pb + 7); }
    if (IN(pb + 8)) {
        pg8::Gemm g{ACT, (const bf16*)(ws + WS_WDN + (size_t)L * 22 * MiB), M, D, FF, 0, 1 << 30, 1 << 30};
        pg8::StaticOrder S; S.init(M, D, F.G, bid);
        pg8::EpiResid E{XO, XO, XBV(ver + 2), SQV(ver + 2)};
        pg8::gemm_phase<pg8::EpiResid, pg8::StaticOrder, true, true>(F.lds, g, S, E, F.wave);
        SEAM(pb + 8);
    }
    if (IN(pb + 9)) {
        pg8::Gemm g{XBV(ver + 2), (const bf16*)(ws + WS_WPG + (size_t)L * 8 * MiB), M, D, D, 0, 1 << 30, 1 << 30};
        pg8::StaticOrder S; S.init(M, D, F.G, bid);
        pg8::EpiPle E{SQV(ver + 2), XO, (const bf16*)(ws + WS_PPO) + (size_t)L * M * D, XO, XBV(ver + 3), SQV(ver + 3)};
        pg8::gemm_phase<pg8::EpiPle, pg8::StaticOrder, true, true>(F.lds, g, S, E, F.wave);
        SEAM(pb + 9);
    }
}

__global__ void __launch_bounds__(NTHR, 2) mega_fwd(Params P) {
    extern __shared__ __attribute__((aligned(16))) unsigned char lds_raw[];
    Frame F;
    F.lds = (LAS unsigned char*)lds_raw;
    F.wave = __builtin_amdgcn_readfirstlane((int)threadIdx.x >> 6); F.ids();
    F.G = gridDim.x; { const int bx = blockIdx.x; F.vcu = (F.G % 8 == 0) ? (bx % 8) * (F.G / 8) + bx / 8 : bx; }
    volatile LAS unsigned* MISC = (volatile LAS unsigned*)(F.lds + MISC_OFF);
    for (int u = F.tid; u < (LDS_BYTES - RING_BYTES) / 4; u += NTHR) ((LAS unsigned*)(F.lds + RING_BYTES))[u] = 0u;
    __syncthreads();
    if (F.tid == 0) {
#pragma unroll
        for (int i = 0; i < 35; ++i) ((LAS unsigned long long*)(F.lds + PTR_OFF))[i] = (unsigned long long)(size_t)P.in[i];
        ((LAS unsigned long long*)(F.lds + PTR_OFF))[T_OUT] = (unsigned long long)(size_t)P.out; ((LAS unsigned long long*)(F.lds + PTR_OFF))[T_WS] = (unsigned long long)(size_t)P.wsp; }
    __syncthreads();
    XcdBarrier bar; bar.bar = nullptr; bar.x = 0; bar.st = nullptr;
#if !MK_PER_PHASE
    (void)xcd_barrier_post((unsigned*)(P.wsp + WS_CTL) + CW_BAR, MISC + 8);
#endif
    const int lo = P.lo, hi = P.hi;
    const int bid = (int)blockIdx.x;

    if (IN(0)) { p_prologue(F); SEAM(0); }
    if (IN(1)) {
        pg8::Gemm g{(const bf16*)(ws + WS_PB), (const bf16*)(ws + WS_WPP), M, 4 * D, PLE, (size_t)M * PLE * 2, 8, 1 << 30};
        pg8::StaticOrder S; S.init(M, 4 * D, F.G, bid);
        pg8::EpiScaleBf16<false> E{(bf16*)(ws + WS_PPO), D, nullptr, D, (size_t)M * D};
        pg8::gemm_phase<pg8::EpiScaleBf16<false>, pg8::StaticOrder, true, true>(F.lds, g, S, E, F.wave);
        SEAM(1);
    }
    layer_phases<0>(F, lo, hi, bar, bid);
    layer_phases<1>(F, lo, hi, bar, bid);
    layer_phases<2>(F, lo, hi, bar, bid);
    layer_phases<3>(F, lo, hi, bar, bid);
    if (IN(NPH - 1)) final_norm_phase(F, XO, INP(I_FINAL_NORM));
#undef IN
#undef SEAM
#undef ws
#undef XO
#undef INP
#undef MO
#undef scr
#undef xcur
#undef XB0
#undef SQ0
#undef Wout
#undef QKV
#undef O12
#undef LSE
#undef MIX
#undef WAG
#undef RKV
#undef T1
#undef YB
#undef BCU
#undef GU
#undef ACT
#undef XBV
#undef SQV
}

extern "C" void kernel_launch(void* const* d_in, const int* in_sizes, int n_in, void* d_out, int out_size, void* d_ws, size_t ws_size, hipStream_t stream) {
    static int grid = 0;
    if (grid == 0) {
        if (n_in != 35 || out_size != M * D || ws_size < WS_END) { fprintf(stderr, "kernel_launch: unexpected problem: n_in %d out %d ws %zu (need %zu)\n", n_in, out_size, ws_size, (size_t)WS_END); grid = -1; return; }
        int dev = 0, cus = 0, per_cu = 0;
        if (hipGetDevice(&dev) != hipSuccess || hipDeviceGetAttribute(&cus, hipDeviceAttributeMultiprocessorCount, dev) != hipSuccess) { grid = -1; return; }
        if (hipFuncSetAttribute((const void*)mega_fwd, hipFuncAttributeMaxDynamicSharedMemorySize, LDS_BYTES) != hipSuccess) { fprintf(stderr, "kernel_launch: hipFuncSetAttribute failed\n"); grid = -1; return; }
        if (hipOccupancyMaxActiveBlocksPerMultiprocessor(&per_cu, (const void*)mega_fwd, NTHR, LDS_BYTES) != hipSuccess || per_cu < 1) fprintf(stderr, "kernel_launch: occupancy query says %d blocks per CU\n", per_cu);
        (void)hipGetLastError();
        grid = cus;
    }
    if (grid < 0) return;
    if (hipMemsetAsync((char*)d_ws + WS_CTL, 0, CTL_ZERO_BYTES, stream) != hipSuccess) return;
    Params a{};
    for (int i = 0; i < 35; ++i) a.in[i] = (const float*)d_in[i];
    a.out = (float*)d_out; a.wsp = (unsigned char*)d_ws;
#if MK_PER_PHASE
    for (int ph = 0; ph < NPH; ++ph) { if (!phase_used(ph)) continue; a.lo = ph; a.hi = ph + 1;
        for (int rep = 0; rep < ((ph == PROBE_PH || ph == PROBE_PH2) ? 1 + PROBE_REPS : 1); ++rep) hipLaunchKernelGGL(mega_fwd, dim3(grid), dim3(NTHR), LDS_BYTES, stream, a); }
#else
    a.lo = 0; a.hi = NPH; hipLaunchKernelGGL(mega_fwd, dim3(grid), dim3(NTHR), LDS_BYTES, stream, a);
#endif
}
```

Baseline: 6.095 ms.

## Fuse FFN conv activation into gate-up GEMM epilogue and overlap weight conversion

Fuses the FFN causal depthwise conv and SiLU gating into the gate/up GEMM epilogue. To do this it interleaves the gate/up weight columns, exchanges halo rows through LDS and scratch, and defers boundary rows to a fixup pass before the down GEMM. This removes the separate activation phase and its GU round trip through memory. Weight conversion for later layers and the PLE projection GEMM are moved into idle workgroups of earlier GEMM phases, and the RWKV state-loader loop is register double-buffered. The changes add complexity and a risk of halo and fixup ordering bugs.

```diff
diff --git a/kernel.hip b/kernel.hip
--- a/kernel.hip
+++ b/kernel.hip
@@ -28,8 +28,8 @@
 
 struct StaticOrder {
     int nM, nN, nwg, G, c;
-    __host__ __device__ void init(int M, int N, int G_, int c_) { nM = M / BM; nN = N / BM; nwg = nM * nN; G = G_; c = c_; }
-    __host__ __device__ bool next(int i, Unit& u) const {
+    __host__ __device__ __forceinline__ void init(int M, int N, int G_, int c_) { nM = M / BM; nN = N / BM; nwg = nM * nN; G = G_; c = c_; }
+    __host__ __device__ __forceinline__ bool next(int i, Unit& u) const {
         const long L = (long)i * G + c; if (L >= nwg) return false;
         int wgid = (int)L; { const int q = nwg / NXCD, r = nwg % NXCD, xcd = wgid % NXCD, off = wgid / NXCD; wgid = (xcd < r ? xcd * (q + 1) : r * (q + 1) + (xcd - r) * q) + off; }
         const int nig = WGM * nN, gid = wgid / nig, fm = gid * WGM, gsz = (nM - fm) < WGM ? (nM - fm) : WGM;
@@ -186,6 +186,66 @@
     }
 };
 
+template <int CTRL> __device__ __forceinline__ float dppf(float x) { return __int_as_float(__builtin_amdgcn_update_dpp(0, __float_as_int(x), CTRL, 0xF, 0xF, true)); }
+constexpr int FFN_F = 5632, FFN_NT = 44;
+struct EpiFfnAct {
+    static constexpr bool PERM = true, AFTER_DRAIN = false;
+    bf16_t* ACT; const float* ssq; const float* cw; const float* cb; float* GH; float* OWN; PG8_LAS float* H;
+    __device__ __forceinline__ void operator()(f32x4 (&acc)[2][2][4][2], const Unit& u, int wr, int wc, int fr, int fq) const {
+        const int row0 = u.pm * BM + wr * 64 + fr, chl = wc * 32 + 8 * fq, ch0 = u.pn * 128 + chl;
+        { float rs[2][4]; rows_rstd(ssq, row0, fq, rs);
+#pragma unroll
+          for (int ai = 0; ai < 2; ++ai)
+#pragma unroll
+              for (int m = 0; m < 4; ++m)
+#pragma unroll
+                  for (int n = 0; n < 2; ++n) { acc[ai][0][m][n] *= rs[ai][m]; acc[ai][1][m][n] *= rs[ai][m]; } }
+        if (fr >= 14) {
+#pragma unroll
+            for (int ai = 0; ai < 2; ++ai)
+#pragma unroll
+                for (int n = 0; n < 2; ++n) *(PG8_LAS f32x4*)(H + ((2 * ai + wr) * 2 + (fr - 14)) * 128 + chl + 4 * n) = acc[ai][0][3][n];
+            if (wr == 1) {
+#pragma unroll
+                for (int n = 0; n < 2; ++n) *(f32x4*)(GH + (((size_t)u.pm * FFN_NT + u.pn) * 2 + (fr - 14)) * 128 + chl + 4 * n) = acc[1][0][3][n]; }
+        }
+        asm volatile("s_waitcnt lgkmcnt(0)" ::: "memory"); __builtin_amdgcn_s_barrier(); asm volatile("" ::: "memory");
+        f32x4 w0[2], w1[2], w2[2], bb[2];
+#pragma unroll
+        for (int n = 0; n < 2; ++n) { w0[n] = *(const f32x4*)(cw + ch0 + 4 * n); w1[n] = *(const f32x4*)(cw + FFN_F + ch0 + 4 * n); w2[n] = *(const f32x4*)(cw + 2 * FFN_F + ch0 + 4 * n); bb[n] = *(const f32x4*)(cb + ch0 + 4 * n); }
+        const bool defer = (u.pm & 7) != 0;
+#pragma unroll
+        for (int ai = 0; ai < 2; ++ai) {
+            const int seg = 2 * ai + wr;
+            f32x4 p1[2], p2[2];
+#pragma unroll
+            for (int n = 0; n < 2; ++n) { f32x4 g = (f32x4){0.f, 0.f, 0.f, 0.f};
+                if (seg > 0 && fr >= 14) g = *(const PG8_LAS f32x4*)(H + ((seg - 1) * 2 + (fr - 14)) * 128 + chl + 4 * n);
+#pragma unroll
+                for (int jj = 0; jj < 4; ++jj) { p1[n][jj] = dppf<0x121>(g[jj]); p2[n][jj] = dppf<0x122>(g[jj]); } }
+#pragma unroll
+            for (int m = 0; m < 4; ++m) {
+                float o[8];
+#pragma unroll
+                for (int n = 0; n < 2; ++n)
+#pragma unroll
+                    for (int jj = 0; jj < 4; ++jj) { const float cur = acc[ai][0][m][n][jj], c1 = dppf<0x121>(cur), c2 = dppf<0x122>(cur);
+                        const float r1 = fr == 0 ? p1[n][jj] : c1, r2 = fr < 2 ? p2[n][jj] : c2;
+                        p1[n][jj] = c1; p2[n][jj] = c2;
+                        const float z = w0[n][jj] * r2 + w1[n][jj] * r1 + w2[n][jj] * cur + bb[n][jj];
+                        o[4 * n + jj] = z * fast_sigmoid(z) * acc[ai][1][m][n][jj]; }
+                const int r = row0 + ai * HALF + m * 16;
+                if (defer && seg == 0 && m == 0 && fr < 2) {
+                    float* ow = OWN + (((size_t)u.pm * FFN_NT + u.pn) * 2 + fr) * 256 + chl;
+#pragma unroll
+                    for (int n = 0; n < 2; ++n) { *(f32x4*)(ow + 4 * n) = acc[0][0][0][n]; *(f32x4*)(ow + 128 + 4 * n) = acc[0][1][0][n]; }
+                } else {
+                    u32x4 w; w.x = cvt_pk_bf16(o[0], o[1]); w.y = cvt_pk_bf16(o[2], o[3]); w.z = cvt_pk_bf16(o[4], o[5]); w.w = cvt_pk_bf16(o[6], o[7]);
+                    *(u32x4*)(ACT + (size_t)r * FFN_F + ch0) = w; }
+            }
+        }
+    }
+};
 template <class Epi, class Sched, bool ALIGN_EPI = false, bool SP2 = false>
 __device__ __forceinline__ void gemm_phase(PG8_LAS unsigned char* lds, const Gemm g, const Sched& S, const Epi& E, const int wid  ) {
     const int lane = fresh_lane(), tid = wid * 64 + lane, wr = wid >> 2, wc = wid & 3, fr = lane & 15, fq = lane >> 4;
@@ -329,12 +389,12 @@
 constexpr size_t WS_SCR = 773 * MiB;
 constexpr size_t WS_END = 1233 * MiB;
 constexpr size_t SC_QKV = 0, SC_O12 = 288 * MiB, SC_LSE = 352 * MiB;
-constexpr size_t SC_GU = 0, SC_ACT = 176 * MiB;
+constexpr size_t SC_GU = 0, SC_ACT = 176 * MiB, SC_GH = 0, SC_OWN = 2 * MiB;
 constexpr size_t SC_MIX = 0, SC_WAG = 0, SC_RKV = 192 * MiB, SC_T1 = 384 * MiB, SC_Y = 396 * MiB;
 constexpr size_t SC_BCU = 0;
 constexpr int CW_BAR = 4096;
 
-constexpr int RING_BYTES = 131072, MISC_OFF = RING_BYTES + 320, LDS_BYTES = 147456;
+constexpr int RING_BYTES = 131072, MISC_OFF = RING_BYTES + 320, HALO_OFF = RING_BYTES + 2048  , LDS_BYTES = 147456;
 
 #define GAS __attribute__((address_space(1)))
 #define LAS __attribute__((address_space(3)))
@@ -446,13 +506,12 @@
        I_RWKV_KK, I_RWKV_KA, I_RWKV_RK, I_RWKV_LNG, I_RWKV_LNB, I_RWKV_WO, I_CONV_NORM, I_CONV_WIN, I_CONV_W, I_CONV_WOUT, I_FFN_NORM, I_FFN_WGU, I_FFN_CONVW, I_FFN_CONVB, I_FFN_WDOWN,
        I_PLE_WPROJ, I_PLE_NORM, I_PLE_WGATE, I_FINAL_NORM };
 
-struct MatI { int in_idx; long long src_off; int gain_idx; int gain_off; long long dst_off; int K, N, Kp, Np; };
-#define MAT(ii, so, gi, go, dof, K_, N_, Kp_, Np_) { ii, (long long)(so), gi, go, (long long)(dof), K_, N_, Kp_, Np_ }
+struct MatI { int in_idx; long long src_off; int gain_idx; int gain_off; long long dst_off; int K, N, Kp, Np; int ilv; };
+#define MAT(ii, so, gi, go, dof, K_, N_, Kp_, Np_) { ii, (long long)(so), gi, go, (long long)(dof), K_, N_, Kp_, Np_, 0 }
+#define MATI(ii, so, gi, go, dof, K_, N_, Kp_, Np_, il) { ii, (long long)(so), gi, go, (long long)(dof), K_, N_, Kp_, Np_, il }
 __device__ const MatI kMats[] = {
     MAT(I_ATTN_WQKV, 0, I_ATTN_NORM, 0, WS_WQKV, D, NQKV, D, NQKV),
-    MAT(I_ATTN_WQKV, (long long)D * NQKV, I_ATTN_NORM, D, WS_WQKV + 72 * MiB, D, NQKV, D, NQKV),
     MAT(I_ATTN_WO, 0, -1, 0, WS_WAO, D, D, D, D),
-    MAT(I_ATTN_WO, (long long)D * D, -1, 0, WS_WAO + 8 * MiB, D, D, D, D),
     MAT(I_RWKV_WRKV, 0, -1, 0, WS_WR1, D, D, D, D),
     MAT(I_RWKV_WRKV, (long long)D * D, -1, 0, WS_WR1 + (size_t)2048 * D * 2, D, D, D, D),
     MAT(I_RWKV_WRKV, 2ll * D * D, -1, 0, WS_WR1 + (size_t)4096 * D * 2, D, D, D, D),
@@ -463,29 +522,33 @@
     MAT(I_RWKV_WA2, 0, -1, 0, WS_WR2 + (size_t)2048 * 256 * 2, 96, D, 256, D),
     MAT(I_RWKV_WG2, 0, -1, 0, WS_WR2 + (size_t)4096 * 256 * 2, 256, D, 256, D),
     MAT(I_RWKV_WO, 0, -1, 0, WS_WRO, D, D, D, D),
-    MAT(I_CONV_WIN, 0, I_CONV_NORM, 0, WS_WCIN, D, 3 * D, D, 3 * D),
-    MAT(I_CONV_WOUT, 0, -1, 0, WS_WCOUT, D, D, D, D),
-    MAT(I_FFN_WGU, 0ll * D * 2 * FF, I_FFN_NORM, 0 * D, WS_WGU + 0 * 44 * MiB, D, 2 * FF, D, 2 * FF),
-    MAT(I_FFN_WGU, 1ll * D * 2 * FF, I_FFN_NORM, 1 * D, WS_WGU + 1 * 44 * MiB, D, 2 * FF, D, 2 * FF),
-    MAT(I_FFN_WGU, 2ll * D * 2 * FF, I_FFN_NORM, 2 * D, WS_WGU + 2 * 44 * MiB, D, 2 * FF, D, 2 * FF),
-    MAT(I_FFN_WGU, 3ll * D * 2 * FF, I_FFN_NORM, 3 * D, WS_WGU + 3 * 44 * MiB, D, 2 * FF, D, 2 * FF),
+    MATI(I_FFN_WGU, 0ll * D * 2 * FF, I_FFN_NORM, 0 * D, WS_WGU + 0 * 44 * MiB, D, 2 * FF, D, 2 * FF, FF),
+    MATI(I_FFN_WGU, 1ll * D * 2 * FF, I_FFN_NORM, 1 * D, WS_WGU + 1 * 44 * MiB, D, 2 * FF, D, 2 * FF, FF),
     MAT(I_FFN_WDOWN, 0ll * FF * D, -1, 0, WS_WDN + 0 * 22 * MiB, FF, D, FF, D),
     MAT(I_FFN_WDOWN, 1ll * FF * D, -1, 0, WS_WDN + 1 * 22 * MiB, FF, D, FF, D),
-    MAT(I_FFN_WDOWN, 2ll * FF * D, -1, 0, WS_WDN + 2 * 22 * MiB, FF, D, FF, D),
-    MAT(I_FFN_WDOWN, 3ll * FF * D, -1, 0, WS_WDN + 3 * 22 * MiB, FF, D, FF, D),
     MAT(I_PLE_WGATE, 0ll * D * D, I_PLE_NORM, 0 * D, WS_WPG + 0 * 8 * MiB, D, D, D, D),
     MAT(I_PLE_WGATE, 1ll * D * D, I_PLE_NORM, 1 * D, WS_WPG + 1 * 8 * MiB, D, D, D, D),
-    MAT(I_PLE_WGATE, 2ll * D * D, I_PLE_NORM, 2 * D, WS_WPG + 2 * 8 * MiB, D, D, D, D),
-    MAT(I_PLE_WGATE, 3ll * D * D, I_PLE_NORM, 3 * D, WS_WPG + 3 * 8 * MiB, D, D, D, D),
     MAT(I_PLE_WPROJ, 0ll * PLE * D, -1, 0, WS_WPP + 0 * MiB, PLE, D, PLE, D),
     MAT(I_PLE_WPROJ, 1ll * PLE * D, -1, 0, WS_WPP + 1 * MiB, PLE, D, PLE, D),
     MAT(I_PLE_WPROJ, 2ll * PLE * D, -1, 0, WS_WPP + 2 * MiB, PLE, D, PLE, D),
     MAT(I_PLE_WPROJ, 3ll * PLE * D, -1, 0, WS_WPP + 3 * MiB, PLE, D, PLE, D),
+    MAT(I_CONV_WIN, 0, I_CONV_NORM, 0, WS_WCIN, D, 3 * D, D, 3 * D),
+    MAT(I_CONV_WOUT, 0, -1, 0, WS_WCOUT, D, D, D, D),
+    MATI(I_FFN_WGU, 2ll * D * 2 * FF, I_FFN_NORM, 2 * D, WS_WGU + 2 * 44 * MiB, D, 2 * FF, D, 2 * FF, FF),
+    MAT(I_FFN_WDOWN, 2ll * FF * D, -1, 0, WS_WDN + 2 * 22 * MiB, FF, D, FF, D),
+    MAT(I_PLE_WGATE, 2ll * D * D, I_PLE_NORM, 2 * D, WS_WPG + 2 * 8 * MiB, D, D, D, D),
+    MAT(I_ATTN_WQKV, (long long)D * NQKV, I_ATTN_NORM, D, WS_WQKV + 72 * MiB, D, NQKV, D, NQKV),
+    MAT(I_ATTN_WO, (long long)D * D, -1, 0, WS_WAO + 8 * MiB, D, D, D, D),
+    MATI(I_FFN_WGU, 3ll * D * 2 * FF, I_FFN_NORM, 3 * D, WS_WGU + 3 * 44 * MiB, D, 2 * FF, D, 2 * FF, FF),
+    MAT(I_FFN_WDOWN, 3ll * FF * D, -1, 0, WS_WDN + 3 * 22 * MiB, FF, D, FF, D),
+    MAT(I_PLE_WGATE, 3ll * D * D, I_PLE_NORM, 3 * D, WS_WPG + 3 * 8 * MiB, D, D, D, D),
 };
 constexpr int NMAT = sizeof(kMats) / sizeof(kMats[0]);
-
-__device__ __forceinline__ void conv_item(const float* W, const float* gain, int K, int N, int Kp, int Np, bf16* WT, LAS float* scr, int item, int lane) {
+static_assert(NMAT == 32, "matrix groups A [0,22) B [22,27) C [27,29) D [29,32)");
+
+__device__ __forceinline__ void conv_item(const float* W, const float* gain, int K, int N, int Kp, int Np, int ilv, bf16* WT, LAS float* scr, int item, int lane) {
     const int nblk = Np / 64, kb = item / nblk, nb = item % nblk, k0 = 64 * kb, n0 = 64 * nb;
+    const int d0 = ilv ? (((n0 % ilv) >> 7) * 256 + (n0 / ilv) * 128 + ((n0 % ilv) & 127)) : n0;
     const int kr = lane >> 3, n4 = lane & 7;
     f32x4 v[2][8];
 #pragma unroll
@@ -505,23 +568,26 @@
 #pragma unroll
         for (int j = 0; j < 4; ++j) { const int nn = (lane >> 3) + 8 * j; const LAS float* sp = scr + (8 * c) * 33 + nn;
             v4u o; o.x = pk2(sp[0 * 33], sp[1 * 33]); o.y = pk2(sp[2 * 33], sp[3 * 33]); o.z = pk2(sp[4 * 33], sp[5 * 33]); o.w = pk2(sp[6 * 33], sp[7 * 33]);
-            *(GAS v4u*)(WT + (size_t)(n0 + 32 * hf + nn) * Kp + k0 + 8 * c) = o; }
+            *(GAS v4u*)(WT + (size_t)(d0 + 32 * hf + nn) * Kp + k0 + 8 * c) = o; }
         LDS_WAIT(); asm volatile("" ::: "memory");
     }
 }
 
+__device__ __forceinline__ void convert_mats(Frame& F, int m_lo, int m_hi, int gw, int NGW) {
+    LAS float* scr = (LAS float*)(F.lds + F.wave * 16384);
+    int it = gw, base = 0;
+    for (int mi = m_lo; mi < m_hi; ++mi) {
+        const MatI mt = kMats[mi]; const int cnt = (mt.Kp / 64) * (mt.Np / 64);
+        const float* src = in_ptr(F, mt.in_idx) + mt.src_off; const float* gain = mt.gain_idx >= 0 ? in_ptr(F, mt.gain_idx) + mt.gain_off : nullptr; bf16* dst = (bf16*)((unsigned char*)in_ptr(F, T_WS) + mt.dst_off);
+        while (it < base + cnt) { conv_item(src, gain, mt.K, mt.N, mt.Kp, mt.Np, mt.ilv, dst, scr, it - base, F.lane); it += NGW; }
+        base += cnt;
+    }
+}
 __device__ __forceinline__ void p_prologue(Frame& F) {
     F.ids();
     unsigned char* const ws_ = (unsigned char*)in_ptr(F, T_WS);
-    LAS float* scr = (LAS float*)(F.lds + F.wave * 16384);
     const int gw = F.vcu * NWAVES + F.wave, NGW = F.G * NWAVES;
-    int it = gw, base = 0;
-    for (int mi = 0; mi < NMAT; ++mi) {
-        const MatI mt = kMats[mi]; const int cnt = (mt.Kp / 64) * (mt.Np / 64);
-        const float* src = in_ptr(F, mt.in_idx) + mt.src_off; const float* gain = mt.gain_idx >= 0 ? in_ptr(F, mt.gain_idx) + mt.gain_off : nullptr; bf16* dst = (bf16*)(ws_ + mt.dst_off);
-        while (it < base + cnt) { conv_item(src, gain, mt.K, mt.N, mt.Kp, mt.Np, dst, scr, it - base, F.lane); it += NGW; }
-        base += cnt;
-    }
+    convert_mats(F, 0, 22, gw, NGW);
     const float* x = in_ptr(F, I_X); bf16* xb = (bf16*)(ws_ + WS_XB); float* ssq = (float*)(ws_ + WS_SSQ);
     for (int m = gw; m < M; m += NGW) {
         const GAS f32x4* xr = (const GAS f32x4*)(x + (size_t)m * D) + F.lane; GAS v2u* o8 = (GAS v2u*)(xb + (size_t)m * D) + F.lane; float s = 0.f;
@@ -680,6 +746,17 @@
             *(GAS v4u*)(ACT + (size_t)(r0 + k) * FF + c) = pack8(o); }
     }
 }
+__device__ __forceinline__ void ffn_fixup(Frame& F, int pm, const float* GH, const float* OWN, bf16* ACT, const float* cw, const float* cb) {
+    if ((pm & 7) == 0) return;
+    for (int idx = F.tid; idx < 44 * 128; idx += NTHR) { const int pn = idx >> 7, c = idx & 127, ch = pn * 128 + c;
+        const float* gh = GH + ((size_t)(pm - 1) * 44 + pn) * 256; const float* ow = OWN + ((size_t)pm * 44 + pn) * 512;
+        const float gm2 = gh[c], gm1 = gh[128 + c], g0 = ow[c], u0 = ow[128 + c], g1 = ow[256 + c], u1 = ow[384 + c];
+        const float w0 = cw[ch], w1 = cw[FF + ch], w2 = cw[2 * FF + ch], b = cb[ch];
+        const float z0 = w0 * gm2 + w1 * gm1 + w2 * g0 + b, z1 = w0 * gm1 + w1 * g0 + w2 * g1 + b;
+        ACT[(size_t)(pm * 256) * FF + ch] = (bf16)f2bf(z0 * pg8::fast_sigmoid(z0) * u0);
+        ACT[(size_t)(pm * 256 + 1) * FF + ch] = (bf16)f2bf(z1 * pg8::fast_sigmoid(z1) * u1); }
+    asm volatile("s_waitcnt vmcnt(0)" ::: "memory");
+}
 __device__ __forceinline__ void conv_mix_phase(Frame& F, const bf16* BCU, bf16* Z, const float* cw) {
     F.ids();
     constexpr int C8 = D / 8;
@@ -735,29 +812,38 @@
         if (wave >= 4) {
             const int st = tid - 256, ts = st >> 4, c4 = st & 15;
             const f32x4 kkc = *(const GAS f32x4*)(k_k + h * 64 + 4 * c4), kac = *(const GAS f32x4*)(k_a + h * 64 + 4 * c4);
-            for (int ci = -1; ci < SEQ / SC_T; ++ci) {
-                if (ci >= 1) {
-                    const int t = st >> 3, v4 = st & 7; const LAS float* yb = (const LAS float*)(F.lds + SC_YOFF + ((ci - 1) & 1) * SC_YB);
-                    *(GAS f32x4*)(Y + gbase + (size_t)((ci - 1) * SC_T + t) * D + 32 * half + 4 * v4) = *(const LAS f32x4*)(yb + t * 32 + 4 * v4);
-                }
-                if (ci + 1 < SEQ / SC_T) {
-                    LAS unsigned char* bp = F.lds + ((ci + 1) & 1) * SC_BUF;
-#pragma unroll
-                    for (int ps = 0; ps < 2; ++ps) { const int tt = ts + 16 * ps; const size_t go = gbase + (size_t)((ci + 1) * SC_T + tt) * D + 4 * c4;
-                        const f32x4 r4 = *(const GAS f32x4*)(RKV + go), k4 = *(const GAS f32x4*)(RKV + (size_t)M * D + go), v4 = *(const GAS f32x4*)(RKV + 2 * (size_t)M * D + go);
-                        const f32x4 w4 = *(const GAS f32x4*)(WAG + go), a4 = *(const GAS f32x4*)(WAG + (size_t)M * D + go);
-                        const f32x4 kr = k4 * kkc; float n2 = (kr[0] * kr[0] + kr[1] * kr[1]) + (kr[2] * kr[2] + kr[3] * kr[3]); n2 = red16(n2);
-                        const float rn = 1.0f / fmaxf(sqrtf(n2), 1e-12f); const f32x4 kk = kr * rn;
-                        const f32x4 kn = k4 * (1.0f + (a4 - 1.0f) * kac);
-                        const int lo = tt * 64 + 4 * c4;
-                        *(LAS f32x4*)(bp + 0 * SC_ARR + lo * 4) = r4; *(LAS f32x4*)(bp + 1 * SC_ARR + lo * 4) = w4; *(LAS f32x4*)(bp + 2 * SC_ARR + lo * 4) = kn;
-                        *(LAS f32x4*)(bp + 3 * SC_ARR + lo * 4) = -kk; *(LAS f32x4*)(bp + 4 * SC_ARR + lo * 4) = kk * a4;
-                        if ((c4 >> 3) == half) *(LAS f32x4*)(bp + 5 * SC_ARR + (tt * 32 + 4 * (c4 & 7)) * 4) = v4; }
-                }
+#define ST_LOAD(RG, chunk_) do { _Pragma("unroll") for (int ps = 0; ps < 2; ++ps) { const size_t go = gbase + (size_t)((chunk_) * SC_T + ts + 16 * ps) * D + 4 * c4; \
+                RG[ps][0] = *(const GAS f32x4*)(RKV + go); RG[ps][1] = *(const GAS f32x4*)(RKV + (size_t)M * D + go); RG[ps][2] = *(const GAS f32x4*)(RKV + 2 * (size_t)M * D + go); \
+                RG[ps][3] = *(const GAS f32x4*)(WAG + go); RG[ps][4] = *(const GAS f32x4*)(WAG + (size_t)M * D + go); } } while (0)
+#define ST_PROC(RG, chunk_) do { LAS unsigned char* bp = F.lds + ((chunk_) & 1) * SC_BUF; _Pragma("unroll") for (int ps = 0; ps < 2; ++ps) { const int tt = ts + 16 * ps; \
+                const f32x4 r4 = RG[ps][0], k4 = RG[ps][1], v4 = RG[ps][2], w4 = RG[ps][3], a4 = RG[ps][4]; \
+                const f32x4 kr = k4 * kkc; float n2 = (kr[0] * kr[0] + kr[1] * kr[1]) + (kr[2] * kr[2] + kr[3] * kr[3]); n2 = red16(n2); \
+                const float rn = 1.0f / fmaxf(sqrtf(n2), 1e-12f); const f32x4 kk = kr * rn; const f32x4 kn = k4 * (1.0f + (a4 - 1.0f) * kac); \
+                const int lo = tt * 64 + 4 * c4; \
+                *(LAS f32x4*)(bp + 0 * SC_ARR + lo * 4) = r4; *(LAS f32x4*)(bp + 1 * SC_ARR + lo * 4) = w4; *(LAS f32x4*)(bp + 2 * SC_ARR + lo * 4) = kn; \
+                *(LAS f32x4*)(bp + 3 * SC_ARR + lo * 4) = -kk; *(LAS f32x4*)(bp + 4 * SC_ARR + lo * 4) = kk * a4; \
+                if ((c4 >> 3) == half) *(LAS f32x4*)(bp + 5 * SC_ARR + (tt * 32 + 4 * (c4 & 7)) * 4) = v4; } } while (0)
+#define ST_FLUSH(chunk_) do { const int t_ = st >> 3, v4_ = st & 7; const LAS float* yb_ = (const LAS float*)(F.lds + SC_YOFF + ((chunk_) & 1) * SC_YB); \
+                *(GAS f32x4*)(Y + gbase + (size_t)((chunk_) * SC_T + t_) * D + 32 * half + 4 * v4_) = *(const LAS f32x4*)(yb_ + t_ * 32 + 4 * v4_); } while (0)
+            constexpr int NCH = SEQ / SC_T;
+            f32x4 RA[2][5], RB[2][5];
+            ST_LOAD(RA, 0); ST_LOAD(RB, 1);
+            ST_PROC(RA, 0);
+            __syncthreads();
+            for (int ci = 0; ci < NCH; ci += 2) {
+                if (ci >= 1) ST_FLUSH(ci - 1);
+                if (ci + 2 < NCH) ST_LOAD(RA, ci + 2);
+                ST_PROC(RB, ci + 1);
+                __syncthreads();
+                ST_FLUSH(ci);
+                if (ci + 3 < NCH) ST_LOAD(RB, ci + 3);
+                if (ci + 2 < NCH) ST_PROC(RA, ci + 2);
                 __syncthreads();
             }
-            {   const int ci = SEQ / SC_T; const int t = st >> 3, v4 = st & 7; const LAS float* yb = (const LAS float*)(F.lds + SC_YOFF + ((ci - 1) & 1) * SC_YB);
-                *(GAS f32x4*)(Y + gbase + (size_t)((ci - 1) * SC_T + t) * D + 32 * half + 4 * v4) = *(const LAS f32x4*)(yb + t * 32 + 4 * v4); }
+            ST_FLUSH(NCH - 1);
+#undef ST_LOAD
+#undef ST_PROC
+#undef ST_FLUSH
         } else {
             const int row = lane >> 3, kg = lane & 7, vr = 8 * wave + row;
             typedef float f32x2 __attribute__((ext_vector_type(2)));
@@ -837,9 +923,10 @@
 
 constexpr int NPH = 43;
 __host__ __device__ constexpr bool phase_used(int ph) {
+    if (ph == 1) return false;
     if (ph < 2 || ph == NPH - 1) return true;
     const int L = (ph - 2) / 10, s = (ph - 2) % 10, kind = L % 3;
-    if (s >= 6) return true;
+    if (s >= 6) return s != 7;
     return kind == 0 ? s < 4 : (kind == 1 ? true : s < 3);
 }
 
@@ -887,6 +974,12 @@
             pg8::StaticOrder S; S.init(M, 6912, F.G, bid);
             pg8::EpiR1 E{RKV, T1, M};
             pg8::gemm_phase<pg8::EpiR1, pg8::StaticOrder, true, true>(F.lds, g, S, E, F.wave);
+            {
+                const int rem = (M / 256) * (6912 / 256) % F.G, nidle = rem ? F.G - rem : 0, ci = bid - rem;
+                F.ids();
+                if (nidle > 0) { if (ci >= 0) convert_mats(F, 22, 27, ci * NWAVES + F.wave, nidle * NWAVES); }
+                else convert_mats(F, 22, 27, bid * NWAVES + F.wave, F.G * NWAVES);
+            }
             SEAM(pb + 1);
         }
         if (IN(pb + 2)) {
@@ -922,14 +1015,34 @@
     if (IN(pb + 6)) {
         pg8::Gemm g{XBV(ver + 1), (const bf16*)(ws + WS_WGU + (size_t)L * 44 * MiB), M, 2 * FF, D, 0, 1 << 30, 1 << 30};
         pg8::StaticOrder S; S.init(M, 2 * FF, F.G, bid);
-        pg8::EpiScaleBf16<true> E{GU, 2 * FF, SQV(ver + 1), 0, 0};
-        pg8::gemm_phase<pg8::EpiScaleBf16<true>, pg8::StaticOrder, true, true>(F.lds, g, S, E, F.wave);
+        pg8::EpiFfnAct E{ACT, SQV(ver + 1), INP(I_FFN_CONVW) + (size_t)L * 3 * FF, INP(I_FFN_CONVB) + (size_t)L * FF, (float*)(scr + SC_GH), (float*)(scr + SC_OWN), (LAS float*)(F.lds + HALO_OFF)};
+        pg8::gemm_phase<pg8::EpiFfnAct, pg8::StaticOrder, true, true>(F.lds, g, S, E, F.wave);
+        {
+            const int rem = (M / 256) * (2 * FF / 256) % F.G, nidle = rem ? F.G - rem : 0, ci = bid - rem;
+            if (nidle > 0 && ci >= 0) {
+                if constexpr (L == 0) {
+                    pg8::Gemm g2{(const bf16*)(ws + WS_PB), (const bf16*)(ws + WS_WPP), M, 4 * D, PLE, (size_t)M * PLE * 2, 8, 1 << 30};
+                    pg8::StaticOrder S2; S2.init(M, 4 * D, nidle, ci);
+                    pg8::EpiScaleBf16<false> E2{(bf16*)(ws + WS_PPO), D, nullptr, D, (size_t)M * D};
+                    pg8::gemm_phase<pg8::EpiScaleBf16<false>, pg8::StaticOrder, true, true>(F.lds, g2, S2, E2, F.wave);
+                } else if constexpr (L == 1) { F.ids(); convert_mats(F, 27, 29, ci * NWAVES + F.wave, nidle * NWAVES); }
+                else if constexpr (L == 2) { F.ids(); convert_mats(F, 29, 32, ci * NWAVES + F.wave, nidle * NWAVES); }
+            } else if (nidle == 0) {
+                if constexpr (L == 0) {
+                    pg8::Gemm g2{(const bf16*)(ws + WS_PB), (const bf16*)(ws + WS_WPP), M, 4 * D, PLE, (size_t)M * PLE * 2, 8, 1 << 30};
+                    pg8::StaticOrder S2; S2.init(M, 4 * D, F.G, bid);
+                    pg8::EpiScaleBf16<false> E2{(bf16*)(ws + WS_PPO), D, nullptr, D, (size_t)M * D};
+                    pg8::gemm_phase<pg8::EpiScaleBf16<false>, pg8::StaticOrder, true, true>(F.lds, g2, S2, E2, F.wave);
+                } else if constexpr (L == 1) { F.ids(); convert_mats(F, 27, 29, bid * NWAVES + F.wave, F.G * NWAVES); }
+                else if constexpr (L == 2) { F.ids(); convert_mats(F, 29, 32, bid * NWAVES + F.wave, F.G * NWAVES); }
+            }
+        }
         SEAM(pb + 6);
     }
-    if (IN(pb + 7)) { ffn_act_phase(F, GU, ACT, INP(I_FFN_CONVW) + (size_t)L * 3 * FF, INP(I_FFN_CONVB) + (size_t)L * FF); SEAM(pb + 7); }
     if (IN(pb + 8)) {
         pg8::Gemm g{ACT, (const bf16*)(ws + WS_WDN + (size_t)L * 22 * MiB), M, D, FF, 0, 1 << 30, 1 << 30};
         pg8::StaticOrder S; S.init(M, D, F.G, bid);
+        { pg8::Unit fu; F.ids(); for (int i = 0; S.next(i, fu); ++i) ffn_fixup(F, fu.pm, (const float*)(scr + SC_GH), (const float*)(scr + SC_OWN), ACT, INP(I_FFN_CONVW) + (size_t)L * 3 * FF, INP(I_FFN_CONVB) + (size_t)L * FF); __syncthreads(); }
         pg8::EpiResid E{XO, XO, XBV(ver + 2), SQV(ver + 2)};
         pg8::gemm_phase<pg8::EpiResid, pg8::StaticOrder, true, true>(F.lds, g, S, E, F.wave);
         SEAM(pb + 8);
@@ -965,13 +1078,6 @@
     const int bid = (int)blockIdx.x;
 
     if (IN(0)) { p_prologue(F); SEAM(0); }
-    if (IN(1)) {
-        pg8::Gemm g{(const bf16*)(ws + WS_PB), (const bf16*)(ws + WS_WPP), M, 4 * D, PLE, (size_t)M * PLE * 2, 8, 1 << 30};
-        pg8::StaticOrder S; S.init(M, 4 * D, F.G, bid);
-        pg8::EpiScaleBf16<false> E{(bf16*)(ws + WS_PPO), D, nullptr, D, (size_t)M * D};
-        pg8::gemm_phase<pg8::EpiScaleBf16<false>, pg8::StaticOrder, true, true>(F.lds, g, S, E, F.wave);
-        SEAM(1);
-    }
     layer_phases<0>(F, lo, hi, bar, bid);
     layer_phases<1>(F, lo, hi, bar, bid);
     layer_phases<2>(F, lo, hi, bar, bid);
```

Result: faster. 5.827 ms (-4.4%).
